# Kernel tuning notes

Hardware: AMD Instinct MI355X
Metric: run time of the kernel (lower is better)

## Reference

```python
"""Hybrid diffusion / flow-matching backbone: 4 interleaved layers over latent tokens with an un-noised context prefix.

Layer i uses token mixer (i mod 2): even layers run bidirectional chunked gated linear attention (GLA), odd layers run multi-head latent attention (MLA, low-rank compressed KV + decoupled 2-D axial rotary key, QK-norm). Every layer is followed by a gated ConvFFN. All sub-layers are pre-RMSNorm + adaLN (shift, scale, gate from SiLU(cond) through a per-layer linear map); latent tokens use c, context tokens use the learned constant c_ctx.

Inputs:  x (BATCH, SEQ, D_MODEL), c (BATCH, D_MODEL), ctx (BATCH, CTX_LEN, D_MODEL), c_ctx (D_MODEL,), plus per-layer weights.
Output:  latent stream (BATCH, SEQ, D_MODEL).
"""
import jax, jax.numpy as jnp
from jax import lax

D_MODEL = 1024
BATCH = 16
SEQ = 4096
DEPTH = 4

GRID_W = 64
CTX_LEN = 256
N_MIXERS = 2
N_GLA_LAYERS = (DEPTH + 1) // 2
N_MLA_LAYERS = DEPTH // 2
EPS = 1e-6

GLA_HEADS = 4
GLA_DK = D_MODEL // 2 // GLA_HEADS
GLA_DV = D_MODEL // GLA_HEADS
GLA_GATE_RANK = 16
GLA_GATE_NORMALIZER = 16.0
GLA_CHUNK = 64
GLA_IN = 2 * GLA_HEADS * GLA_DK + 2 * GLA_HEADS * GLA_DV

MLA_HEADS = 8
MLA_NOPE = 128
MLA_ROPE = 64
MLA_QK = MLA_NOPE + MLA_ROPE
MLA_V = 128
MLA_Q_RANK = 384
MLA_KV_RANK = 256
MLA_DOWN = MLA_Q_RANK + MLA_KV_RANK + MLA_ROPE
ROPE_THETA = 10000.0
ROPE_FREQS = MLA_ROPE // 4
Q_BLOCK = 128

D_FF = 2816
CONV_W = 3


def rmsnorm(x, g):
    xf = x.astype(jnp.float32)
    y = xf * lax.rsqrt(jnp.mean(xf * xf, axis=-1, keepdims=True) + EPS)
    return (y * g.astype(jnp.float32)).astype(x.dtype)


def ada_modulation(cond, w, b):
    m = jax.nn.silu(cond) @ w + b
    return jnp.split(m, 6, axis=-1)


def modulate(x, g, shift, scale):
    return rmsnorm(x, g) * (1 + scale[..., None, :]) + shift[..., None, :]


def axial_rope_tables(length):
    rows = length // GRID_W
    t = jnp.arange(rows * GRID_W)
    row = (t // GRID_W).astype(jnp.float32)
    col = (t % GRID_W).astype(jnp.float32)
    inv = ROPE_THETA ** (-jnp.arange(ROPE_FREQS, dtype=jnp.float32) / ROPE_FREQS)
    ang = jnp.stack([row[:, None] * inv, col[:, None] * inv], axis=1)
    return jnp.cos(ang)[:, None], jnp.sin(ang)[:, None]


def apply_axial_rope(x, cos, sin):
    xr = x.astype(jnp.float32).reshape(*x.shape[:-1], 2, 2, ROPE_FREQS)
    x1, x2 = xr[..., 0, :], xr[..., 1, :]
    out = jnp.stack([x1 * cos - x2 * sin, x1 * sin + x2 * cos], axis=-2)
    return out.reshape(x.shape).astype(x.dtype)


def gla_project(h, w_in):
    B, L, _ = h.shape
    q, k, v, r = jnp.split(h @ w_in, [GLA_HEADS * GLA_DK, 2 * GLA_HEADS * GLA_DK,
                                      2 * GLA_HEADS * GLA_DK + GLA_HEADS * GLA_DV], axis=-1)
    q = q.reshape(B, L, GLA_HEADS, GLA_DK) * (GLA_DK ** -0.5)
    k = k.reshape(B, L, GLA_HEADS, GLA_DK)
    v = v.reshape(B, L, GLA_HEADS, GLA_DV)
    return q, k, v, r


def gla_log_decay(h, w1, w2, b):
    z = ((h @ w1) @ w2 + b).astype(jnp.float32)
    return (jax.nn.log_sigmoid(z) / GLA_GATE_NORMALIZER).reshape(*h.shape[:-1], GLA_HEADS, GLA_DK)


def gla_chunked(q, k, v, g, s0):
    B, L, H, _ = q.shape
    n = L // GLA_CHUNK
    def chunks(a):
        return a.reshape(B, n, GLA_CHUNK, H, a.shape[-1]).astype(jnp.float32)
    qc, kc, vc, gc = chunks(q), chunks(k), chunks(v), chunks(g)
    b = jnp.cumsum(gc, axis=2)
    b_last = b[:, :, -1:]
    q_dec = qc * jnp.exp(b)
    k_intra = kc * jnp.exp(-b)
    k_state = kc * jnp.exp(b_last - b)
    mask = jnp.tril(jnp.ones((GLA_CHUNK, GLA_CHUNK), dtype=bool))
    scores = jnp.where(mask, jnp.einsum('bnthd,bnshd->bnhts', q_dec, k_intra), 0.0)
    o_intra = jnp.einsum('bnhts,bnshv->bnthv', scores, vc)

    def step(S, xs):
        qd, ks, vv, bl = xs
        o = jnp.einsum('bthd,bhdv->bthv', qd, S)
        S = S * jnp.exp(bl)[..., None] + jnp.einsum('bthd,bthv->bhdv', ks, vv)
        return S, o

    xs = (jnp.moveaxis(q_dec, 1, 0), jnp.moveaxis(k_state, 1, 0),
          jnp.moveaxis(vc, 1, 0), jnp.moveaxis(b_last[:, :, 0], 1, 0))
    s_final, o_inter = lax.scan(step, s0.astype(jnp.float32), xs)
    o = o_intra + jnp.moveaxis(o_inter, 0, 1)
    return o.reshape(B, L, H, v.shape[-1]).astype(v.dtype), s_final


def gla_bidirectional(q, k, v, g_fwd, g_bwd, s_fwd0, s_bwd0):
    o_f, s_f = gla_chunked(q, k, v, g_fwd, s_fwd0)
    flip = lambda a: jnp.flip(a, axis=1)
    o_b, s_b = gla_chunked(flip(q), flip(k), flip(v), flip(g_bwd), s_bwd0)
    return o_f + flip(o_b), s_f, s_b


def gla_output(o, r, out_norm, w_out):
    B, L = o.shape[:2]
    o = rmsnorm(o, out_norm).reshape(B, L, GLA_HEADS * GLA_DV)
    return (o * jax.nn.silu(r)) @ w_out


def gla_mixer(h, hc, w_in, gate_w1, gate_w2, gate_b, out_norm, w_out, need_ctx_out):
    B = h.shape[0]
    s0 = jnp.zeros((B, GLA_HEADS, GLA_DK, GLA_DV), jnp.float32)
    qc, kc, vc, rc = gla_project(hc, w_in)
    gfc = gla_log_decay(hc, gate_w1[0], gate_w2[0], gate_b[0])
    gbc = gla_log_decay(hc, gate_w1[1], gate_w2[1], gate_b[1])
    oc, s_fwd, s_bwd = gla_bidirectional(qc, kc, vc, gfc, gbc, s0, s0)
    q, k, v, r = gla_project(h, w_in)
    gf = gla_log_decay(h, gate_w1[0], gate_w2[0], gate_b[0])
    gb = gla_log_decay(h, gate_w1[1], gate_w2[1], gate_b[1])
    o, _, _ = gla_bidirectional(q, k, v, gf, gb, s_fwd, s_bwd)
    out = gla_output(o, r, out_norm, w_out)
    out_c = gla_output(oc, rc, out_norm, w_out) if need_ctx_out else None
    return out, out_c


def split_norm(t, g):
    return jnp.concatenate([rmsnorm(t[..., :MLA_NOPE], g[:MLA_NOPE]),
                            rmsnorm(t[..., MLA_NOPE:], g[MLA_NOPE:])], axis=-1)


def mla_qkv(h, w_down, q_lora_norm, kv_lora_norm, w_uq, w_ukv, q_norm, k_norm, rope, want_q):
    B, L, _ = h.shape
    c_q, c_kv, k_pe = jnp.split(h @ w_down, [MLA_Q_RANK, MLA_Q_RANK + MLA_KV_RANK], axis=-1)
    kv = (rmsnorm(c_kv, kv_lora_norm) @ w_ukv).reshape(B, L, MLA_HEADS, MLA_NOPE + MLA_V)
    k_nope, v = kv[..., :MLA_NOPE], kv[..., MLA_NOPE:]
    k_nope = rmsnorm(k_nope, k_norm[:MLA_NOPE])
    k_pe = rmsnorm(k_pe, k_norm[MLA_NOPE:])[:, :, None, :]
    if rope is not None:
        k_pe = apply_axial_rope(k_pe, *rope)
    k = jnp.concatenate([k_nope, jnp.broadcast_to(k_pe, (B, L, MLA_HEADS, MLA_ROPE))], axis=-1)
    q = None
    if want_q:
        q = split_norm((rmsnorm(c_q, q_lora_norm) @ w_uq).reshape(B, L, MLA_HEADS, MLA_QK), q_norm)
        if rope is not None:
            q = jnp.concatenate([q[..., :MLA_NOPE], apply_axial_rope(q[..., MLA_NOPE:], *rope)], axis=-1)
    return q, k, v


def block_softmax_attention(q, k, v):
    B, L, H, Dh = q.shape
    nb = L // Q_BLOCK
    scale = Dh ** -0.5
    qb = jnp.moveaxis(q.reshape(B, nb, Q_BLOCK, H, Dh), 1, 0)
    def one(qblk):
        s = jnp.einsum('bqhd,bkhd->bhqk', qblk, k).astype(jnp.float32) * scale
        p = jax.nn.softmax(s, axis=-1).astype(v.dtype)
        return jnp.einsum('bhqk,bkhv->bqhv', p, v)
    o = lax.map(one, qb)
    return jnp.moveaxis(o, 0, 1).reshape(B, L, H, v.shape[-1])


def mla_mixer(h, hc, w_down, q_lora_norm, kv_lora_norm, w_uq, w_ukv, q_norm, k_norm, w_out, rope, need_ctx_out):
    B, L, _ = h.shape
    qc, kc, vc = mla_qkv(hc, w_down, q_lora_norm, kv_lora_norm, w_uq, w_ukv, q_norm, k_norm, None, need_ctx_out)
    q, k, v = mla_qkv(h, w_down, q_lora_norm, kv_lora_norm, w_uq, w_ukv, q_norm, k_norm, rope, True)
    o = block_softmax_attention(q, jnp.concatenate([kc, k], axis=1), jnp.concatenate([vc, v], axis=1))
    out = o.reshape(B, L, MLA_HEADS * MLA_V) @ w_out
    out_c = None
    if need_ctx_out:
        oc = block_softmax_attention(qc, kc, vc)
        out_c = oc.reshape(B, hc.shape[1], MLA_HEADS * MLA_V) @ w_out
    return out, out_c


def depthwise_conv3(u, w, b):
    up = jnp.pad(u, ((0, 0), (1, 1), (0, 0)))
    return up[:, :-2] * w[0] + up[:, 1:-1] * w[1] + up[:, 2:] * w[2] + b


def conv_ffn(h, w_up, conv_w, conv_b, w_down):
    u = depthwise_conv3(h @ w_up, conv_w, conv_b)
    a, g = jnp.split(u, 2, axis=-1)
    return (jax.nn.silu(g) * a) @ w_down


def setup_inputs(seed: int = 0) -> dict:
    key = jax.random.key(seed)
    ks = jax.random.split(key, 32)
    nrm = lambda k, shape, s: jax.random.normal(k, shape, jnp.float32) * s
    gain = lambda k, shape: 1.0 + 0.05 * jax.random.normal(k, shape, jnp.float32)
    return {
        'x': nrm(ks[0], (BATCH, SEQ, D_MODEL), 1.0),
        'c': nrm(ks[1], (BATCH, D_MODEL), 1.0),
        'ctx': nrm(ks[2], (BATCH, CTX_LEN, D_MODEL), 1.0),
        'c_ctx': nrm(ks[3], (D_MODEL,), 1.0),
        'w_ada': nrm(ks[4], (DEPTH, D_MODEL, 6 * D_MODEL), 0.5 * D_MODEL ** -0.5),
        'b_ada': nrm(ks[5], (DEPTH, 6 * D_MODEL), 0.02),
        'norm_mix': gain(ks[6], (DEPTH, D_MODEL)),
        'norm_ffn': gain(ks[7], (DEPTH, D_MODEL)),
        'gla_w_in': nrm(ks[8], (N_GLA_LAYERS, D_MODEL, GLA_IN), D_MODEL ** -0.5),
        'gla_gate_w1': nrm(ks[9], (N_GLA_LAYERS, 2, D_MODEL, GLA_GATE_RANK), D_MODEL ** -0.5),
        'gla_gate_w2': nrm(ks[10], (N_GLA_LAYERS, 2, GLA_GATE_RANK, GLA_HEADS * GLA_DK), GLA_GATE_RANK ** -0.5),
        'gla_gate_b': nrm(ks[11], (N_GLA_LAYERS, 2, GLA_HEADS * GLA_DK), 0.1),
        'gla_out_norm': gain(ks[12], (N_GLA_LAYERS, GLA_DV)),
        'gla_w_out': nrm(ks[13], (N_GLA_LAYERS, GLA_HEADS * GLA_DV, D_MODEL), (GLA_HEADS * GLA_DV) ** -0.5),
        'mla_w_down': nrm(ks[14], (N_MLA_LAYERS, D_MODEL, MLA_DOWN), D_MODEL ** -0.5),
        'mla_q_lora_norm': gain(ks[15], (N_MLA_LAYERS, MLA_Q_RANK)),
        'mla_kv_lora_norm': gain(ks[16], (N_MLA_LAYERS, MLA_KV_RANK)),
        'mla_w_uq': nrm(ks[17], (N_MLA_LAYERS, MLA_Q_RANK, MLA_HEADS * MLA_QK), MLA_Q_RANK ** -0.5),
        'mla_w_ukv': nrm(ks[18], (N_MLA_LAYERS, MLA_KV_RANK, MLA_HEADS * (MLA_NOPE + MLA_V)), MLA_KV_RANK ** -0.5),
        'mla_q_norm': gain(ks[19], (N_MLA_LAYERS, MLA_QK)),
        'mla_k_norm': gain(ks[20], (N_MLA_LAYERS, MLA_QK)),
        'mla_w_out': nrm(ks[21], (N_MLA_LAYERS, MLA_HEADS * MLA_V, D_MODEL), (MLA_HEADS * MLA_V) ** -0.5),
        'ffn_w_up': nrm(ks[22], (DEPTH, D_MODEL, 2 * D_FF), D_MODEL ** -0.5),
        'ffn_conv_w': nrm(ks[23], (DEPTH, CONV_W, 2 * D_FF), CONV_W ** -0.5),
        'ffn_conv_b': nrm(ks[24], (DEPTH, 2 * D_FF), 0.02),
        'ffn_w_down': nrm(ks[25], (DEPTH, D_FF, D_MODEL), D_FF ** -0.5),
    }


def reference(x, c, ctx, c_ctx, w_ada, b_ada, norm_mix, norm_ffn,
              gla_w_in, gla_gate_w1, gla_gate_w2, gla_gate_b, gla_out_norm, gla_w_out,
              mla_w_down, mla_q_lora_norm, mla_kv_lora_norm, mla_w_uq, mla_w_ukv,
              mla_q_norm, mla_k_norm, mla_w_out,
              ffn_w_up, ffn_conv_w, ffn_conv_b, ffn_w_down):
    rope = axial_rope_tables(x.shape[1])
    xc = ctx
    for i in range(DEPTH):
        last = i == DEPTH - 1
        j = i // N_MIXERS
        sh1, sc1, g1, sh2, sc2, g2 = ada_modulation(c, w_ada[i], b_ada[i])
        csh1, csc1, cg1, csh2, csc2, cg2 = ada_modulation(c_ctx, w_ada[i], b_ada[i])
        h = modulate(x, norm_mix[i], sh1, sc1)
        hc = modulate(xc, norm_mix[i], csh1, csc1)
        if i % N_MIXERS == 0:
            o, oc = gla_mixer(h, hc, gla_w_in[j], gla_gate_w1[j], gla_gate_w2[j], gla_gate_b[j],
                              gla_out_norm[j], gla_w_out[j], not last)
        else:
            o, oc = mla_mixer(h, hc, mla_w_down[j], mla_q_lora_norm[j], mla_kv_lora_norm[j],
                              mla_w_uq[j], mla_w_ukv[j], mla_q_norm[j], mla_k_norm[j], mla_w_out[j],
                              rope, not last)
        x = x + g1[:, None, :] * o
        x = x + g2[:, None, :] * conv_ffn(modulate(x, norm_ffn[i], sh2, sc2),
                                          ffn_w_up[i], ffn_conv_w[i], ffn_conv_b[i], ffn_w_down[i])
        if not last:
            xc = xc + cg1 * oc
            xc = xc + cg2 * conv_ffn(modulate(xc, norm_ffn[i], csh2, csc2),
                                     ffn_w_up[i], ffn_conv_w[i], ffn_conv_b[i], ffn_w_down[i])
    return x
```

## Files before the change

kernel.hip:

```cpp
#include <hip/hip_runtime.h>
#include <hip/hip_cooperative_groups.h>
#include <cstdio>
#include <cstdint>
namespace cg = cooperative_groups;

#ifndef MK_MULTI
#define MK_MULTI 0
#endif

#define LAS __attribute__((address_space(3)))
#define DI __device__ __forceinline__
typedef unsigned short bf16_t;
typedef short bf16x8 __attribute__((ext_vector_type(8)));
typedef short s16x4 __attribute__((ext_vector_type(4)));
typedef float f32x2 __attribute__((ext_vector_type(2)));
typedef float f32x4 __attribute__((ext_vector_type(4)));
typedef float f32x16 __attribute__((ext_vector_type(16)));
typedef unsigned u32x2 __attribute__((ext_vector_type(2)));
typedef unsigned u32x4 __attribute__((ext_vector_type(4)));

constexpr int DM = 1024, NB = 16, SEQ = 4096, CTXL = 256;
constexpr int TL = NB * SEQ, TC = NB * CTXL, MR = TL + TC;
constexpr int KEYS = CTXL + SEQ;
constexpr int DFF = 2816, DFFH = 1408;
constexpr int NTHREADS = 512;
constexpr int LDS_BYTES = 131072 + 12288;
constexpr int XCH_OFF = 131072;
constexpr int NPH = 41;

constexpr size_t SZ_GIN = 3328ull * 1024 * 2, SZ_SQ = 1024ull * 1024 * 2, SZ_MDOWN = 768ull * 1024 * 2, SZ_MUQ = 1536ull * 384 * 2,
                 SZ_MUKV = 2048ull * 256 * 2, SZ_FUP = 5632ull * 1024 * 2, SZ_FDOWN = 1024ull * 2816 * 2;
constexpr size_t WS_GIN = 0;
constexpr size_t WS_GOUT = WS_GIN + 2 * SZ_GIN;
constexpr size_t WS_MDOWN = WS_GOUT + 2 * SZ_SQ;
constexpr size_t WS_MUQ = WS_MDOWN + 2 * SZ_MDOWN;
constexpr size_t WS_MUKV = WS_MUQ + 2 * SZ_MUQ;
constexpr size_t WS_MOUT = WS_MUKV + 2 * SZ_MUKV;
constexpr size_t WS_FUP = WS_MOUT + 2 * SZ_SQ;
constexpr size_t WS_FDOWN = WS_FUP + 4 * SZ_FUP;
constexpr size_t WS_MOD = WS_FDOWN + 4 * SZ_FDOWN;
constexpr size_t SZ_MOD = 4ull * 17 * 6144 * 4;
constexpr size_t WS_XC = WS_MOD + ((SZ_MOD + 255) / 256) * 256;
constexpr size_t WS_H = WS_XC + (size_t)TC * 1024 * 4;
constexpr size_t WS_R = WS_H + (size_t)MR * 1024 * 2;
constexpr size_t WS_QKVR = WS_R;
constexpr size_t WS_LR = WS_QKVR + (size_t)MR * 3072 * 2;
constexpr size_t WS_OF = WS_LR + (size_t)MR * 32 * 4;
constexpr size_t WS_OB = WS_OF + (size_t)MR * 1024 * 2;
constexpr size_t WS_GLA_END = WS_OB + (size_t)MR * 1024 * 2;
constexpr size_t WS_QRAW = WS_R;
constexpr size_t WS_DN = WS_R;
constexpr size_t WS_CQN = WS_QRAW + (size_t)MR * 1536 * 2;
constexpr size_t WS_CKVN = WS_CQN + (size_t)MR * 384 * 2;
constexpr size_t WS_KB = WS_CKVN + (size_t)MR * 256 * 2;
constexpr size_t WS_VB = WS_KB + (size_t)NB * KEYS * 1536 * 2;
constexpr size_t WS_MLA_END = WS_VB + (size_t)NB * KEYS * 1024 * 2;
constexpr size_t WS_ACT = WS_R;
constexpr size_t WS_HALO = WS_ACT + (size_t)MR * 2816 * 2;
constexpr size_t WS_FFN_END = WS_HALO + 272ull * 22 * 4 * 256 * 4;
constexpr size_t WS_END = WS_GLA_END > WS_MLA_END ? (WS_GLA_END > WS_FFN_END ? WS_GLA_END : WS_FFN_END) : (WS_MLA_END > WS_FFN_END ? WS_MLA_END : WS_FFN_END);
static_assert(WS_END <= (1ull << 30), "workspace over 1 GiB");

struct Params { const float* in[28]; int ph_lo, ph_hi; };

DI unsigned cvt_pk_bf16(float lo, float hi) { unsigned r; asm("v_cvt_pk_bf16_f32 %0, %1, %2" : "=v"(r) : "v"(lo), "v"(hi)); return r; }
DI float bf_lo(unsigned u) { return __uint_as_float(u << 16); }
DI float bf_hi(unsigned u) { return __uint_as_float(u & 0xffff0000u); }
DI bf16_t f2bf(float f) { return (bf16_t)(cvt_pk_bf16(f, 0.f) & 0xffffu); }
DI float wave_sum(float v) {
#pragma unroll
    for (int o = 32; o >= 1; o >>= 1) v += __shfl_xor(v, o);
    return v;
}
DI float silu_f(float v) { return v * __builtin_amdgcn_rcpf(1.0f + __expf(-v)); }
DI int crow(int r, int hi) { return (r & 3) + 8 * (r >> 2) + 4 * hi; }
DI int tid_opq() { int t = threadIdx.x; asm volatile("" : "+v"(t)); return t; }
DI int opq(int i) { asm volatile("" : "+s"(i)); return i; }

namespace pg8 {
constexpr int BM = 256, BK = 64, HALF = 128, HTB = HALF * BK * 2, STAGE_BYTES = 8 * HTB, NXCD = 8, WGM = 8;
DI int lds_byte(int r, int c) { const int st = (r >> 4) * 2 + (c >> 5), rr = r & 15, cc = c & 31, ob = rr * 64 + cc * 2; return st * 1024 + (ob ^ (((ob >> 9) & 1) << 5)); }
DI void stage_rc(int b, int& R, int& C) { const int st = b / 1024, sb = b % 1024, swz = sb ^ (((sb >> 9) & 1) << 5); R = (st >> 1) * 16 + swz / 64; C = (st & 1) * 32 + (swz % 64) / 2; }
DI int perm32(int rho) { const int n = rho >> 4, i = rho & 15; return 8 * (i >> 2) + 4 * n + (i & 3); }
struct Unit { int pm, pn; };
struct Gemm { const bf16_t* A; const bf16_t* Bt; int M, N, K, lda, ldb; };
struct StaticOrder {
    int nM, nN, nwg, G, c;
    DI void init(int M, int N, int G_, int c_) { nM = M / BM; nN = N / BM; nwg = nM * nN; G = G_; c = c_; }
    DI bool next(int i, Unit& u) const {
        const long L = (long)i * G + c; if (L >= nwg) return false;
        int wgid = (int)L; { const int q = nwg / NXCD, r = nwg % NXCD, xcd = wgid % NXCD, off = wgid / NXCD; wgid = (xcd < r ? xcd * (q + 1) : r * (q + 1) + (xcd - r) * q) + off; }
        const int nig = WGM * nN, gid = wgid / nig, fm = gid * WGM, gsz = (nM - fm) < WGM ? (nM - fm) : WGM;
        u.pm = fm + ((wgid % nig) % gsz); u.pn = (wgid % nig) / gsz; return true;
    }
};

template <class Epi, int KIND>
DI void gemm_phase(LAS unsigned char* lds, const Gemm g, const StaticOrder& S, const Epi& E) {
    constexpr bool perm = Epi::template perm_of<KIND>();
    const int tid = tid_opq(), wid = __builtin_amdgcn_readfirstlane(tid >> 6), lane = tid & 63, wr = wid >> 2, wc = wid & 3, fr = lane & 15, fq = lane >> 4;
    const int K = g.K, nt = K / BK;
    unsigned voffA[2], voffB[2];
#pragma unroll
    for (int i = 0; i < 2; ++i) { int R, C; stage_rc(tid * 16 + i * 8192, R, C); const int Rb = perm ? ((R & ~31) + perm32(R & 31)) : R;
        voffA[i] = (unsigned)(R * g.lda + C) * 2u; voffB[i] = (unsigned)(Rb * g.ldb + C) * 2u; }
    const size_t kstep = (size_t)(BK * 2);
    const size_t hstepA = (size_t)HALF * g.lda * 2, hstepB = (size_t)HALF * g.ldb * 2;
    const size_t tstepA = 2 * hstepA, tstepB = 2 * hstepB;
    const unsigned ldsw = (unsigned)wid * 1024u;
    const int aoff = lds_byte(wr * 64 + fr, fq * 8), boff = lds_byte(wc * 32 + fr, fq * 8);
#define PG8_SA(b, h) (((b) * 2 + (h)) * HTB)
#define PG8_SB(b, h) ((4 + (b) * 2 + (h)) * HTB)
#define PG8_STAGE(bufoff, gbase, voff) do { _Pragma("unroll") for (int _i = 0; _i < 2; ++_i) \
        __builtin_amdgcn_global_load_lds((const unsigned*)((const char*)(gbase) + (voff)[_i]), (LAS unsigned*)(lds + (bufoff) + ldsw + _i * 8192), 16, 0, 0); } while (0)
#define PG8_LDA(dst, b, h) do { _Pragma("unroll") for (int m = 0; m < 4; ++m) _Pragma("unroll") for (int k = 0; k < 2; ++k) dst[m][k] = *(const LAS bf16x8*)(lds + PG8_SA(b, h) + aoff + m * 2048 + k * 1024); } while (0)
#define PG8_LDB(dst, b, h) do { _Pragma("unroll") for (int n = 0; n < 2; ++n) _Pragma("unroll") for (int k = 0; k < 2; ++k) dst[n][k] = *(const LAS bf16x8*)(lds + PG8_SB(b, h) + boff + n * 2048 + k * 1024); } while (0)
#define PG8_MMA(ai, bj, At, Bt) do { __builtin_amdgcn_s_setprio(1); _Pragma("unroll") for (int m = 0; m < 4; ++m) _Pragma("unroll") for (int n = 0; n < 2; ++n) _Pragma("unroll") for (int k = 0; k < 2; ++k) \
        acc[ai][bj][m][n] = __builtin_amdgcn_mfma_f32_16x16x32_bf16(Bt[n][k], At[m][k], acc[ai][bj][m][n], 0, 0, 0); __builtin_amdgcn_s_setprio(0); } while (0)
#define PG8_WAIT_V(n) asm volatile("s_waitcnt vmcnt(" #n ")" ::: "memory")
#define PG8_WAIT_L(n) asm volatile("s_waitcnt lgkmcnt(" #n ")" ::: "memory")
#define PG8_BAR __builtin_amdgcn_s_barrier()
#define PG8_SCHED __builtin_amdgcn_sched_barrier(0)
    Unit cur, nxt; int ui = 0;
    if (!S.next(0, cur)) return;
    f32x4 acc[2][2][4][2];
#pragma unroll
    for (int a = 0; a < 2; ++a)
#pragma unroll
        for (int b = 0; b < 2; ++b)
#pragma unroll
            for (int m = 0; m < 4; ++m)
#pragma unroll
                for (int n = 0; n < 2; ++n) acc[a][b][m][n] = (f32x4){0.f, 0.f, 0.f, 0.f};
    bf16x8 At[4][2], B0[2][2], B1[2][2];
    const char* cA = (const char*)g.A + (size_t)cur.pm * tstepA; const char* cB = (const char*)g.Bt + (size_t)cur.pn * tstepB;
    PG8_STAGE(PG8_SB(0, 0), cB, voffB); PG8_STAGE(PG8_SA(0, 0), cA, voffA); PG8_STAGE(PG8_SB(0, 1), cB + hstepB, voffB); PG8_STAGE(PG8_SA(0, 1), cA + hstepA, voffA);
    if (wr == 1) PG8_BAR;
    PG8_WAIT_V(4); PG8_BAR;
    PG8_STAGE(PG8_SB(1, 0), cB + kstep, voffB); PG8_STAGE(PG8_SA(1, 0), cA + kstep, voffA); PG8_STAGE(PG8_SB(1, 1), cB + hstepB + kstep, voffB);
    PG8_WAIT_V(6); PG8_BAR;
    for (;;) {
        const bool has_next = S.next(ui + 1, nxt);
        const char* nA = has_next ? (const char*)g.A + (size_t)nxt.pm * tstepA : cA; const char* nB = has_next ? (const char*)g.Bt + (size_t)nxt.pn * tstepB : cB;
        for (int t = 0; t < nt; t += 2) {
            const bool last = (t == nt - 2);
            const char* a1 = cA + (size_t)(t + 1) * kstep;
            const char* a2 = last ? nA : cA + (size_t)(t + 2) * kstep; const char* b2 = last ? nB : cB + (size_t)(t + 2) * kstep;
            const char* a3 = a2 + kstep; const char* b3 = b2 + kstep;
            PG8_LDB(B0, 0, 0); PG8_SCHED; PG8_LDA(At, 0, 0); PG8_STAGE(PG8_SA(1, 1), a1 + hstepA, voffA);
            PG8_WAIT_L(8); PG8_BAR; PG8_WAIT_L(0); PG8_MMA(0, 0, At, B0); PG8_BAR; PG8_SCHED;
            PG8_LDB(B1, 0, 1); PG8_STAGE(PG8_SB(0, 0), b2, voffB);
            PG8_BAR; PG8_WAIT_L(0); PG8_MMA(0, 1, At, B1); PG8_BAR;
            PG8_LDA(At, 0, 1); PG8_STAGE(PG8_SA(0, 0), a2, voffA);
            PG8_BAR; PG8_WAIT_L(0); PG8_MMA(1, 0, At, B0); PG8_BAR; PG8_SCHED;
            PG8_STAGE(PG8_SB(0, 1), b2 + hstepB, voffB);
            PG8_WAIT_V(6); PG8_BAR; PG8_MMA(1, 1, At, B1); PG8_BAR;
            PG8_LDB(B0, 1, 0); PG8_SCHED; PG8_LDA(At, 1, 0); PG8_STAGE(PG8_SA(0, 1), a2 + hstepA, voffA);
            PG8_WAIT_L(8); PG8_BAR; PG8_WAIT_L(0); PG8_MMA(0, 0, At, B0); PG8_BAR; PG8_SCHED;
            PG8_LDB(B1, 1, 1); PG8_STAGE(PG8_SB(1, 0), b3, voffB);
            PG8_BAR; PG8_WAIT_L(0); PG8_MMA(0, 1, At, B1); PG8_BAR;
            PG8_LDA(At, 1, 1); PG8_STAGE(PG8_SA(1, 0), a3, voffA);
            PG8_BAR; PG8_WAIT_L(0); PG8_MMA(1, 0, At, B0); PG8_BAR; PG8_SCHED;
            PG8_STAGE(PG8_SB(1, 1), b3 + hstepB, voffB);
            PG8_WAIT_V(6); PG8_BAR; PG8_MMA(1, 1, At, B1); PG8_BAR;
        }
        E.template run<KIND>(acc, cur, wr, wc, fr, fq);
        if (!has_next) break;
#pragma unroll
        for (int a = 0; a < 2; ++a)
#pragma unroll
            for (int b = 0; b < 2; ++b)
#pragma unroll
                for (int m = 0; m < 4; ++m)
#pragma unroll
                    for (int n = 0; n < 2; ++n) acc[a][b][m][n] = (f32x4){0.f, 0.f, 0.f, 0.f};
        cur = nxt; cA = nA; cB = nB; ++ui;
    }
    PG8_WAIT_V(0);
    if (wr == 0) PG8_BAR;
    PG8_BAR;
#undef PG8_SA
#undef PG8_SB
#undef PG8_STAGE
#undef PG8_LDA
#undef PG8_LDB
#undef PG8_MMA
#undef PG8_WAIT_V
#undef PG8_WAIT_L
#undef PG8_BAR
#undef PG8_SCHED
}
}

enum { EPI_BF16 = 0, EPI_GLA_IN = 1, EPI_RESID = 2, EPI_UKV = 3, EPI_FFN_UP = 4 };
DI float dpp_ror1(float v) { return __int_as_float(__builtin_amdgcn_update_dpp(0, __float_as_int(v), 0x121, 0xf, 0xf, false)); }
DI float dpp_ror15(float v) { return __int_as_float(__builtin_amdgcn_update_dpp(0, __float_as_int(v), 0x12F, 0xf, 0xf, false)); }
struct Epi {
    int ldc; LAS float* xch;
    void* q0; void* q1; void* q2; void* q3; void* q4;
    static DI f32x4 ror1_4(f32x4 v) { float a, b, c, d;
        asm volatile("s_nop 1\n\tv_mov_b32_dpp %0, %4 row_ror:1 row_mask:0xf bank_mask:0xf\n\tv_mov_b32_dpp %1, %5 row_ror:1 row_mask:0xf bank_mask:0xf\n\tv_mov_b32_dpp %2, %6 row_ror:1 row_mask:0xf bank_mask:0xf\n\tv_mov_b32_dpp %3, %7 row_ror:1 row_mask:0xf bank_mask:0xf"
                     : "=&v"(a), "=&v"(b), "=&v"(c), "=&v"(d) : "v"(v[0]), "v"(v[1]), "v"(v[2]), "v"(v[3]));
        return (f32x4){a, b, c, d}; }
    static DI f32x2 ror1_2(f32x2 v) { float a, b;
        asm volatile("s_nop 1\n\tv_mov_b32_dpp %0, %2 row_ror:1 row_mask:0xf bank_mask:0xf\n\tv_mov_b32_dpp %1, %3 row_ror:1 row_mask:0xf bank_mask:0xf" : "=&v"(a), "=&v"(b) : "v"(v[0]), "v"(v[1]));
        return (f32x2){a, b}; }
    static DI f32x2 ror15_2(f32x2 v) { float a, b;
        asm volatile("s_nop 1\n\tv_mov_b32_dpp %0, %2 row_ror:15 row_mask:0xf bank_mask:0xf\n\tv_mov_b32_dpp %1, %3 row_ror:15 row_mask:0xf bank_mask:0xf" : "=&v"(a), "=&v"(b) : "v"(v[0]), "v"(v[1]));
        return (f32x2){a, b}; }
    static DI f32x4 ror15_4(f32x4 v) { float a, b, c, d;
        asm volatile("s_nop 1\n\tv_mov_b32_dpp %0, %4 row_ror:15 row_mask:0xf bank_mask:0xf\n\tv_mov_b32_dpp %1, %5 row_ror:15 row_mask:0xf bank_mask:0xf\n\tv_mov_b32_dpp %2, %6 row_ror:15 row_mask:0xf bank_mask:0xf\n\tv_mov_b32_dpp %3, %7 row_ror:15 row_mask:0xf bank_mask:0xf"
                     : "=&v"(a), "=&v"(b), "=&v"(c), "=&v"(d) : "v"(v[0]), "v"(v[1]), "v"(v[2]), "v"(v[3]));
        return (f32x4){a, b, c, d}; }
    DI void ffn_up(const f32x4 (&acc)[2][2][4][2], const pg8::Unit& u, int wr, int wc, int fr, int fq) const {
        bf16_t* O = (bf16_t*)q0; const float* cw = (const float*)q1; const float* cb = (const float*)q2; float* halo = (float*)q3;
        const int cl = wc * 32 + 8 * fq;
#define XW(ST, TB, BJ, V0, V1) do { LAS float* xp_ = xch + ((((ST) + 1) * 2 + (TB)) * 2 + (BJ)) * 128 + cl; *(LAS f32x4*)xp_ = (V0); *(LAS f32x4*)(xp_ + 4) = (V1); } while (0)
        if (fr == 0) { XW(wr, 0, 0, acc[0][0][0][0], acc[0][0][0][1]); XW(wr, 0, 1, acc[0][1][0][0], acc[0][1][0][1]); XW(2 + wr, 0, 0, acc[1][0][0][0], acc[1][0][0][1]); XW(2 + wr, 0, 1, acc[1][1][0][0], acc[1][1][0][1]); }
        if (fr == 15) { XW(wr, 1, 0, acc[0][0][3][0], acc[0][0][3][1]); XW(wr, 1, 1, acc[0][1][3][0], acc[0][1][3][1]); XW(2 + wr, 1, 0, acc[1][0][3][0], acc[1][0][3][1]); XW(2 + wr, 1, 1, acc[1][1][3][0], acc[1][1][3][1]); }
        { const f32x4 zz = (f32x4){0.f, 0.f, 0.f, 0.f}; if (fr == 0 && wr == 0) { XW(-1, 1, 0, zz, zz); XW(-1, 1, 1, zz, zz); } if (fr == 15 && wr == 1) { XW(4, 0, 0, zz, zz); XW(4, 0, 1, zz, zz); } }
#undef XW
        {
            float* hp = halo + (size_t)(u.pm * 22 + u.pn) * 4 * 256 + cl;
            if (wr == 0 && fr < 2) { float* h2 = hp + fr * 256; *(f32x4*)h2 = acc[0][0][0][0]; *(f32x4*)(h2 + 4) = acc[0][0][0][1]; *(f32x4*)(h2 + 128) = acc[0][1][0][0]; *(f32x4*)(h2 + 132) = acc[0][1][0][1]; }
            if (wr == 1 && fr >= 14) { float* h2 = hp + (fr - 12) * 256; *(f32x4*)h2 = acc[1][0][3][0]; *(f32x4*)(h2 + 4) = acc[1][0][3][1]; *(f32x4*)(h2 + 128) = acc[1][1][3][0]; *(f32x4*)(h2 + 132) = acc[1][1][3][1]; }
        }
        asm volatile("s_waitcnt lgkmcnt(0)" ::: "memory"); __builtin_amdgcn_s_barrier(); asm volatile("" ::: "memory"); __builtin_amdgcn_s_barrier(); asm volatile("" ::: "memory");
        const int rowt = u.pm * 256 + wr * 64 + fr;
        const bool f0 = fr == 0, f15 = fr == 15;
        f32x2 sg[2][4][4];
#define SILU2(v) (f32x2){silu_f(v[0]), silu_f(v[1])}
#define H2(V, HH) __builtin_shufflevector(V, V, 2 * (HH), 2 * (HH) + 1)
#define CONV_GROUP(BJ, Q, AI, OP) do { \
            const int st = 2 * (AI) + wr; \
            const f32x2 pb = *(const LAS f32x2*)(xch + (((st) * 2 + 1) * 2 + (BJ)) * 128 + cl + 2 * (Q)); \
            const f32x2 nb = *(const LAS f32x2*)(xch + (((st + 2) * 2 + 0) * 2 + (BJ)) * 128 + cl + 2 * (Q)); \
            const f32x2 c0 = H2(acc[AI][BJ][0][(Q) >> 1], (Q) & 1), c1 = H2(acc[AI][BJ][1][(Q) >> 1], (Q) & 1), c2 = H2(acc[AI][BJ][2][(Q) >> 1], (Q) & 1), c3 = H2(acc[AI][BJ][3][(Q) >> 1], (Q) & 1); \
            const f32x2 R0 = ror1_2(c0), L0 = ror15_2(c0), L1 = ror15_2(c1); \
            { const f32x2 v = w0 * (f0 ? pb : R0) + w1 * c0 + w2 * (f15 ? L1 : L0) + bb; OP(sg[AI][0][Q], v); } \
            __builtin_amdgcn_sched_barrier(0); \
            const f32x2 R1 = ror1_2(c1), L2 = ror15_2(c2); \
            { const f32x2 v = w0 * (f0 ? R0 : R1) + w1 * c1 + w2 * (f15 ? L2 : L1) + bb; OP(sg[AI][1][Q], v); } \
            __builtin_amdgcn_sched_barrier(0); \
            const f32x2 R2 = ror1_2(c2), L3 = ror15_2(c3); \
            { const f32x2 v = w0 * (f0 ? R1 : R2) + w1 * c2 + w2 * (f15 ? L3 : L2) + bb; OP(sg[AI][2][Q], v); } \
            __builtin_amdgcn_sched_barrier(0); \
            const f32x2 R3 = ror1_2(c3); \
            { const f32x2 v = w0 * (f0 ? R2 : R3) + w1 * c3 + w2 * (f15 ? nb : L3) + bb; OP(sg[AI][3][Q], v); } \
            __builtin_amdgcn_sched_barrier(0); } while (0)
#define OP_G(dst, v) dst = SILU2(v)
#define OP_A(dst, v) dst *= v
#define CONV_W(BJ, Q) const int ch = (BJ) * 2816 + u.pn * 128 + cl + 2 * (Q); \
            const f32x2 w0 = *(const f32x2*)(cw + ch), w1 = *(const f32x2*)(cw + 5632 + ch), w2 = *(const f32x2*)(cw + 2 * 5632 + ch), bb = *(const f32x2*)(cb + ch);
        { CONV_W(1, 0) CONV_GROUP(1, 0, 0, OP_G); CONV_GROUP(1, 0, 1, OP_G); }
        { CONV_W(1, 1) CONV_GROUP(1, 1, 0, OP_G); CONV_GROUP(1, 1, 1, OP_G); }
        { CONV_W(1, 2) CONV_GROUP(1, 2, 0, OP_G); CONV_GROUP(1, 2, 1, OP_G); }
        { CONV_W(1, 3) CONV_GROUP(1, 3, 0, OP_G); CONV_GROUP(1, 3, 1, OP_G); }
        { CONV_W(0, 0) CONV_GROUP(0, 0, 0, OP_A); CONV_GROUP(0, 0, 1, OP_A); }
        { CONV_W(0, 1) CONV_GROUP(0, 1, 0, OP_A); CONV_GROUP(0, 1, 1, OP_A); }
        { CONV_W(0, 2) CONV_GROUP(0, 2, 0, OP_A); CONV_GROUP(0, 2, 1, OP_A); }
        { CONV_W(0, 3) CONV_GROUP(0, 3, 0, OP_A); CONV_GROUP(0, 3, 1, OP_A); }
#undef CONV_W
#undef CONV_GROUP
#undef OP_G
#undef OP_A
#undef SILU2
#undef H2
#define ST16(AI, MM) do { u32x4 w_; w_.x = cvt_pk_bf16(sg[AI][MM][0][0], sg[AI][MM][0][1]); w_.y = cvt_pk_bf16(sg[AI][MM][1][0], sg[AI][MM][1][1]); w_.z = cvt_pk_bf16(sg[AI][MM][2][0], sg[AI][MM][2][1]); w_.w = cvt_pk_bf16(sg[AI][MM][3][0], sg[AI][MM][3][1]); \
            *(u32x4*)(O + (size_t)(rowt + (AI) * 128 + (MM) * 16) * 2816 + u.pn * 128 + cl) = w_; } while (0)
        ST16(0, 0); ST16(0, 1); ST16(0, 2); ST16(0, 3); ST16(1, 0); ST16(1, 1); ST16(1, 2); ST16(1, 3);
#undef ST16
    }
    template <int K> static constexpr bool perm_of() { return K != EPI_RESID; }
    template <int kind> DI void run(const f32x4 (&acc)[2][2][4][2], const pg8::Unit& u, int wr, int wc, int fr, int fq) const {
        asm volatile("" : "+v"(fr), "+v"(fq));
        if constexpr (kind == EPI_FFN_UP) { ffn_up(acc, u, wr, wc, fr, fq); return; }
        if constexpr (kind == EPI_RESID) {
            const float* base_l = (const float*)q0; const float* base_c = (const float*)q1; float* out_l = (float*)q2; float* out_c = (float*)q3; const float* gate = (const float*)q4;
            const int bidx = u.pm < 256 ? (u.pm >> 4) : 16;
            const float* gv = gate + (size_t)bidx * 6144;
            const float* bp = u.pm < 256 ? base_l + (size_t)u.pm * 256 * 1024 : base_c + (size_t)(u.pm - 256) * 256 * 1024;
            float* op = u.pm < 256 ? out_l + (size_t)u.pm * 256 * 1024 : out_c + (size_t)(u.pm - 256) * 256 * 1024;
            const int col0 = u.pn * 256 + wc * 32 + 4 * fq;
            f32x4 gt[2][2];
#pragma unroll
            for (int bj = 0; bj < 2; ++bj)
#pragma unroll
                for (int n = 0; n < 2; ++n) gt[bj][n] = *(const f32x4*)(gv + col0 + bj * 128 + n * 16);
#pragma unroll
            for (int ai = 0; ai < 2; ++ai)
#pragma unroll
                for (int m = 0; m < 4; ++m) {
                    const size_t off = (size_t)(ai * 128 + wr * 64 + m * 16 + fr) * 1024 + col0;
#pragma unroll
                    for (int bj = 0; bj < 2; ++bj)
#pragma unroll
                        for (int n = 0; n < 2; ++n) {
                            const f32x4 bs = *(const f32x4*)(bp + off + bj * 128 + n * 16);
                            *(f32x4*)(op + off + bj * 128 + n * 16) = bs + gt[bj][n] * acc[ai][bj][m][n];
                        }
                }
            return;
        } else {
        bf16_t* O = (bf16_t*)q0; float* lr = (float*)q1; bf16_t* KB = (bf16_t*)q0; bf16_t* VB = (bf16_t*)q1;
        const int rowt = u.pm * 256 + wr * 64 + fr;
#pragma unroll
        for (int ai = 0; ai < 2; ++ai)
#pragma unroll
            for (int m = 0; m < 4; ++m) {
                const int row = rowt + ai * 128 + m * 16;
#pragma unroll
                for (int bj = 0; bj < 2; ++bj) {
                    f32x4 v0 = acc[ai][bj][m][0], v1 = acc[ai][bj][m][1];
                    const int cin = bj * 128 + wc * 32 + 8 * fq;
                    if constexpr (kind == EPI_GLA_IN) {
                        if (u.pn == 12) {
                            if (bj == 0 && wc == 0) { float* lp = lr + (size_t)row * 32 + 8 * fq; *(f32x4*)lp = v0; *(f32x4*)(lp + 4) = v1; }
                            continue;
                        }
                        if (u.pn < 2) { v0 *= 0.08838834764831845f; v1 *= 0.08838834764831845f; }
                    }
                    u32x4 w; w.x = cvt_pk_bf16(v0[0], v0[1]); w.y = cvt_pk_bf16(v0[2], v0[3]); w.z = cvt_pk_bf16(v1[0], v1[1]); w.w = cvt_pk_bf16(v1[2], v1[3]);
                    if constexpr (kind == EPI_UKV) {
                        int key;
                        if (u.pm < 256) { const int b = u.pm >> 4; key = b * KEYS + CTXL + (row - b * SEQ); }
                        else { const int b = u.pm - 256; key = b * KEYS + (row - TL - b * CTXL); }
                        const int cc = wc * 32 + 8 * fq;
                        if (bj == 0) *(u32x4*)(KB + (size_t)key * 1536 + u.pn * 192 + cc) = w;
                        else *(u32x4*)(VB + (size_t)key * 1024 + u.pn * 128 + cc) = w;
                    } else {
                        *(u32x4*)(O + (size_t)row * ldc + u.pn * 256 + cin) = w;
                    }
                }
            }
        }
    }
};

DI void prep_phase(const Params& p, LAS unsigned char* lds) {
    const int tid = tid_opq();
    unsigned char* ws = (unsigned char*)p.in[opq(27)];
    LAS float* tl = (LAS float*)lds;
    const float* in_c = p.in[opq(1)]; const float* in_cctx = p.in[opq(3)]; const float* in_wada = p.in[opq(4)]; const float* in_bada = p.in[opq(5)];
    const float* in_gin = p.in[opq(8)]; const float* in_w1 = p.in[opq(9)]; const float* in_gout = p.in[opq(13)]; const float* in_mdown = p.in[opq(14)];
    const float* in_uq = p.in[opq(17)]; const float* in_ukv = p.in[opq(18)]; const float* in_mout = p.in[opq(21)]; const float* in_fup = p.in[opq(22)]; const float* in_fdown = p.in[opq(25)];
    constexpr int T0 = 1536, T2 = 512, T3 = 352, T4 = 288, T5 = 256, T6 = 512, T7 = 5632, T8 = 2816;
    constexpr int NTILE = T0 + T2 + T3 + T4 + T5 + T6 + T7 + T8;
    for (int t = blockIdx.x; t < NTILE; t += gridDim.x) {
        const float* src; int N, k0, n0, ld; bf16_t* dst;
        int q = t;
        if (q < T0) { const int j = q / 768, r = q % 768, kt = r / 48, nt = r % 48; src = in_gin + (size_t)j * 1024 * 3072; N = 3072; k0 = kt * 64; n0 = nt * 64;
            dst = (bf16_t*)(ws + WS_GIN + j * SZ_GIN) + (size_t)n0 * 1024 + k0; ld = 1024; }
        else if ((q -= T0) < T2) { const int j = q / 256, r = q % 256, kt = r / 16, nt = r % 16; src = in_gout + (size_t)j * 1024 * 1024; N = 1024; k0 = kt * 64; n0 = nt * 64;
            dst = (bf16_t*)(ws + WS_GOUT + j * SZ_SQ) + (size_t)n0 * 1024 + k0; ld = 1024; }
        else if ((q -= T2) < T3) { const int j = q / 176, r = q % 176, kt = r / 11, nt = r % 11; src = in_mdown + (size_t)j * 1024 * 704; N = 704; k0 = kt * 64; n0 = nt * 64;
            dst = (bf16_t*)(ws + WS_MDOWN + j * SZ_MDOWN) + (size_t)n0 * 1024 + k0; ld = 1024; }
        else if ((q -= T3) < T4) { const int j = q / 144, r = q % 144, kt = r / 24, nt = r % 24; src = in_uq + (size_t)j * 384 * 1536; N = 1536; k0 = kt * 64; n0 = nt * 64;
            dst = (bf16_t*)(ws + WS_MUQ + j * SZ_MUQ) + (size_t)n0 * 384 + k0; ld = 384; }
        else if ((q -= T4) < T5) { const int j = q / 128, r = q % 128, kt = r / 32, nt = r % 32; src = in_ukv + (size_t)j * 256 * 2048; N = 2048; k0 = kt * 64; n0 = nt * 64;
            dst = (bf16_t*)(ws + WS_MUKV + j * SZ_MUKV) + (size_t)n0 * 256 + k0; ld = 256; }
        else if ((q -= T5) < T6) { const int j = q / 256, r = q % 256, kt = r / 16, nt = r % 16; src = in_mout + (size_t)j * 1024 * 1024; N = 1024; k0 = kt * 64; n0 = nt * 64;
            dst = (bf16_t*)(ws + WS_MOUT + j * SZ_SQ) + (size_t)n0 * 1024 + k0; ld = 1024; }
        else if ((q -= T6) < T7) { const int i = q / 1408, r = q % 1408, kt = r / 88, nt = r % 88; src = in_fup + (size_t)i * 1024 * 5632; N = 5632; k0 = kt * 64; n0 = nt * 64;
            const int isg = n0 >= DFF ? 1 : 0, cc = n0 - isg * DFF, drow = (cc >> 7) * 256 + isg * 128 + (cc & 127);
            dst = (bf16_t*)(ws + WS_FUP + (size_t)i * SZ_FUP) + (size_t)drow * 1024 + k0; ld = 1024; }
        else { q -= T7; const int i = q / 704, r = q % 704, kt = r / 16, nt = r % 16; src = in_fdown + (size_t)i * 2816 * 1024; N = 1024; k0 = kt * 64; n0 = nt * 64;
            dst = (bf16_t*)(ws + WS_FDOWN + (size_t)i * SZ_FDOWN) + (size_t)n0 * 2816 + k0; ld = 2816; }
#pragma unroll
        for (int i = 0; i < 8; ++i) { const int r = (tid >> 6) + 8 * i, c = tid & 63; tl[c * 65 + r] = src[(size_t)(k0 + r) * N + n0 + c]; }
        __syncthreads();
#pragma unroll
        for (int i = 0; i < 4; ++i) { const int rr = (tid >> 5) + 16 * i, c2 = (tid & 31) * 2; const float a = tl[rr * 65 + c2], b = tl[rr * 65 + c2 + 1];
            *(unsigned*)(dst + (size_t)rr * ld + c2) = cvt_pk_bf16(a, b); }
        __syncthreads();
    }
    const int gtid = blockIdx.x * NTHREADS + tid, gstride = gridDim.x * NTHREADS;
    for (int idx = gtid; idx < 65536; idx += gstride) {
        const int k = idx & 1023, r = (idx >> 10) & 15, dir = (idx >> 14) & 1, j = idx >> 15;
        const float v = in_w1[((size_t)(j * 2 + dir) * 1024 + k) * 16 + r];
        ((bf16_t*)(ws + WS_GIN + j * SZ_GIN))[(size_t)(3072 + dir * 16 + r) * 1024 + k] = f2bf(v);
    }
    for (int idx = gtid; idx < 2 * 114688; idx += gstride) { const int j = idx / 114688, o = idx % 114688; ((unsigned*)(ws + WS_GIN + j * SZ_GIN + 3104ull * 1024 * 2))[o] = 0u; }
    for (int idx = gtid; idx < 2 * 32768; idx += gstride) { const int j = idx / 32768, o = idx % 32768; ((unsigned*)(ws + WS_MDOWN + j * SZ_MDOWN + 704ull * 1024 * 2))[o] = 0u; }
    LAS float* sl = (LAS float*)lds;
    LAS float* red = (LAS float*)(lds + 81920);
    __syncthreads();
    for (int idx = tid; idx < 17 * 1024; idx += NTHREADS) { const int r = idx >> 10, k = idx & 1023; const float v = r < 16 ? in_c[r * 1024 + k] : in_cctx[k]; sl[k * 20 + r] = v / (1.0f + __expf(-v)); }
    __syncthreads();
    float* mod = (float*)(ws + WS_MOD);
    for (int it = blockIdx.x; it < 384; it += gridDim.x) {
        const int layer = it / 96, n0 = (it % 96) * 64, nn = tid & 63, ks = tid >> 6;
        const float* W = in_wada + (size_t)layer * 1024 * 6144 + n0 + nn;
        float acc[17];
#pragma unroll
        for (int r = 0; r < 17; ++r) acc[r] = 0.f;
        for (int kk = 0; kk < 128; ++kk) {
            const int k = ks * 128 + kk; const float w = W[(size_t)k * 6144];
            const f32x4 s0 = *(const LAS f32x4*)(sl + k * 20), s1 = *(const LAS f32x4*)(sl + k * 20 + 4), s2 = *(const LAS f32x4*)(sl + k * 20 + 8), s3 = *(const LAS f32x4*)(sl + k * 20 + 12);
            const float s16 = sl[k * 20 + 16];
#pragma unroll
            for (int j = 0; j < 4; ++j) { acc[j] += s0[j] * w; acc[4 + j] += s1[j] * w; acc[8 + j] += s2[j] * w; acc[12 + j] += s3[j] * w; }
            acc[16] += s16 * w;
        }
#pragma unroll
        for (int r = 0; r < 17; ++r) red[(ks * 17 + r) * 64 + nn] = acc[r];
        __syncthreads();
        for (int o = tid; o < 17 * 64; o += NTHREADS) { const int r = o >> 6, c = o & 63; float s = in_bada[layer * 6144 + n0 + c];
#pragma unroll
            for (int k8 = 0; k8 < 8; ++k8) s += red[(k8 * 17 + r) * 64 + c];
            mod[(size_t)(layer * 17 + r) * 6144 + n0 + c] = s; }
        __syncthreads();
    }
}

DI void norm_phase(const float* xl, const float* xc, const float* gain, const float* modl, int sh_off, int sc_off, bf16_t* h) {
    const int tid = tid_opq(), wave = tid >> 6, lane = tid & 63;
    for (int row = blockIdx.x * 8 + wave; row < MR; row += gridDim.x * 8) {
        const float* src = row < TL ? xl + (size_t)row * 1024 : xc + (size_t)(row - TL) * 1024;
        const float* mb = modl + (size_t)(row < TL ? (row >> 12) : 16) * 6144;
        f32x4 v[4]; float ss = 0.f;
#pragma unroll
        for (int i = 0; i < 4; ++i) { v[i] = *(const f32x4*)(src + i * 256 + lane * 4); ss += v[i][0] * v[i][0] + v[i][1] * v[i][1] + v[i][2] * v[i][2] + v[i][3] * v[i][3]; }
        ss = wave_sum(ss);
        const float rstd = rsqrtf(ss * (1.0f / 1024.0f) + 1e-6f);
#pragma unroll
        for (int i = 0; i < 4; ++i) {
            const int c = i * 256 + lane * 4;
            const f32x4 g = *(const f32x4*)(gain + c), sc = *(const f32x4*)(mb + sc_off + c), sh = *(const f32x4*)(mb + sh_off + c);
            const f32x4 y = (v[i] * rstd * g) * (sc + 1.0f) + sh;
            u32x2 w; w.x = cvt_pk_bf16(y[0], y[1]); w.y = cvt_pk_bf16(y[2], y[3]);
            *(u32x2*)(h + (size_t)row * 1024 + c) = w;
        }
    }
}

DI void scan_phase(const bf16_t* qkvr, const float* lr, const float* w2, const float* gb, bf16_t* of, bf16_t* ob, LAS unsigned char* lds) {
    constexpr int QD = 0, KI = 17408, KST = 34816, VT = 53248, ST = 71680, PP = 106496, LRS = 115712, SEG = 123904, BL = 128000;
    const int tid = tid_opq(), wave = __builtin_amdgcn_readfirstlane(tid >> 6), lane = tid & 63;
    const int l31 = lane & 31, lh = lane >> 5, l15 = lane & 15, lq = lane >> 4;
    for (int item = blockIdx.x; item < 256; item += gridDim.x) {
        const int b = item >> 4, dir = (item >> 3) & 1, h = (item >> 1) & 3, dvh = item & 1;
        bf16_t* obuf = dir ? ob : of;
        const int d0 = 2 * lane;
        float w2r[16][2];
#pragma unroll
        for (int r = 0; r < 16; ++r) { const f32x2 t = *(const f32x2*)(w2 + (size_t)(dir * 16 + r) * 512 + h * 128 + d0); w2r[r][0] = t.x; w2r[r][1] = t.y; }
        const f32x2 gbias = *(const f32x2*)(gb + dir * 512 + h * 128 + d0);
        f32x16 Sacc[2];
#pragma unroll
        for (int i = 0; i < 16; ++i) { Sacc[0][i] = 0.f; Sacc[1][i] = 0.f; }
        __syncthreads();
        for (int o = tid; o < 34816 / 16; o += NTHREADS) *(LAS u32x4*)(lds + ST + o * 16) = (u32x4){0u, 0u, 0u, 0u};
        unsigned qv[8], kv[8], vv[8]; f32x4 lrv = (f32x4){0.f, 0.f, 0.f, 0.f};
        const int qcol = h * 128 + d0, kcol = 512 + h * 128 + d0, vcol = 1024 + h * 256 + dvh * 128 + d0;
#define SCAN_ROWBASE(c, rb, sg) do { if (dir == 0) { sg = 1; rb = (c) < 4 ? TL + b * CTXL + (c) * 64 : b * SEQ + ((c) - 4) * 64; } \
                                     else { sg = -1; rb = (c) < 4 ? TL + b * CTXL + 255 - (c) * 64 : b * SEQ + 4095 - ((c) - 4) * 64; } } while (0)
#define SCAN_LOAD(c) do { int rb_, sg_; SCAN_ROWBASE(c, rb_, sg_); \
        _Pragma("unroll") for (int i = 0; i < 8; ++i) { const size_t ro = (size_t)(rb_ + sg_ * (wave * 8 + i)) * 3072; \
            qv[i] = *(const unsigned*)(qkvr + ro + qcol); kv[i] = *(const unsigned*)(qkvr + ro + kcol); vv[i] = *(const unsigned*)(qkvr + ro + vcol); } \
        if (tid < 256) lrv = *(const f32x4*)(lr + (size_t)(rb_ + sg_ * (tid >> 2)) * 32 + dir * 16 + (tid & 3) * 4); } while (0)
        SCAN_LOAD(0);
        if (tid < 256) *(LAS f32x4*)(lds + LRS + (tid >> 2) * 64 + (tid & 3) * 16) = lrv;
        __syncthreads();
        for (int c = 0; c < 68; ++c) {
            int rowbase, sgn; SCAN_ROWBASE(c, rowbase, sgn);
            const LAS float* lrs = (const LAS float*)(lds + LRS + (c & 1) * 4096);
            float bl0[8], bl1[8]; float cum0 = 0.f, cum1 = 0.f;
#pragma unroll
            for (int i = 0; i < 8; ++i) {
                const int s = wave * 8 + i;
                float z0 = gbias.x, z1 = gbias.y;
#pragma unroll
                for (int r4 = 0; r4 < 4; ++r4) { const f32x4 lv = *(const LAS f32x4*)(lrs + s * 16 + r4 * 4);
#pragma unroll
                    for (int j = 0; j < 4; ++j) { z0 += lv[j] * w2r[r4 * 4 + j][0]; z1 += lv[j] * w2r[r4 * 4 + j][1]; } }
                const float g0 = (fminf(z0, 0.f) - __logf(1.0f + __expf(-fabsf(z0)))) * 0.0625f;
                const float g1 = (fminf(z1, 0.f) - __logf(1.0f + __expf(-fabsf(z1)))) * 0.0625f;
                cum0 += g0; cum1 += g1; bl0[i] = cum0; bl1[i] = cum1;
            }
            *(LAS f32x2*)(lds + SEG + (wave * 128 + d0) * 4) = (f32x2){cum0, cum1};
            __syncthreads();
            float off0 = 0.f, off1 = 0.f, tot0 = 0.f, tot1 = 0.f;
#pragma unroll
            for (int w = 0; w < 8; ++w) { const f32x2 t = *(const LAS f32x2*)(lds + SEG + (w * 128 + d0) * 4); tot0 += t.x; tot1 += t.y; if (w < wave) { off0 += t.x; off1 += t.y; } }
            if (wave == 0) *(LAS f32x2*)(lds + BL + d0 * 4) = (f32x2){tot0, tot1};
            {
                unsigned ks0[4], ks1[4], vt0[4], vt1[4];
#pragma unroll
                for (int i = 0; i < 8; ++i) {
                    const int s = wave * 8 + i;
                    const float b0 = off0 + bl0[i], b1 = off1 + bl1[i];
                    const float q0 = bf_lo(qv[i]), q1 = bf_hi(qv[i]), k0 = bf_lo(kv[i]), k1 = bf_hi(kv[i]);
                    *(LAS unsigned*)(lds + QD + s * 272 + d0 * 2) = cvt_pk_bf16(q0 * __expf(b0), q1 * __expf(b1));
                    *(LAS unsigned*)(lds + KI + s * 272 + d0 * 2) = cvt_pk_bf16(k0 * __expf(-b0), k1 * __expf(-b1));
                    const float e0 = k0 * __expf(tot0 - b0), e1 = k1 * __expf(tot1 - b1);
                    if (i & 1) { ks0[i >> 1] = (ks0[i >> 1] & 0xffffu) | (cvt_pk_bf16(0.f, e0) & 0xffff0000u); ks1[i >> 1] = (ks1[i >> 1] & 0xffffu) | (cvt_pk_bf16(0.f, e1) & 0xffff0000u);
                                 vt0[i >> 1] = (vt0[i >> 1] & 0xffffu) | (vv[i] << 16); vt1[i >> 1] = (vt1[i >> 1] & 0xffffu) | (vv[i] & 0xffff0000u); }
                    else { ks0[i >> 1] = cvt_pk_bf16(e0, 0.f) & 0xffffu; ks1[i >> 1] = cvt_pk_bf16(e1, 0.f) & 0xffffu; vt0[i >> 1] = vv[i] & 0xffffu; vt1[i >> 1] = vv[i] >> 16; }
                }
                *(LAS u32x4*)(lds + KST + d0 * 144 + wave * 16) = (u32x4){ks0[0], ks0[1], ks0[2], ks0[3]};
                *(LAS u32x4*)(lds + KST + (d0 + 1) * 144 + wave * 16) = (u32x4){ks1[0], ks1[1], ks1[2], ks1[3]};
                *(LAS u32x4*)(lds + VT + d0 * 144 + wave * 16) = (u32x4){vt0[0], vt0[1], vt0[2], vt0[3]};
                *(LAS u32x4*)(lds + VT + (d0 + 1) * 144 + wave * 16) = (u32x4){vt1[0], vt1[1], vt1[2], vt1[3]};
            }
            __syncthreads();
            if (c + 1 < 68) SCAN_LOAD(c + 1);
            {
                const int t0 = 16 * (wave >> 1);
#pragma unroll
                for (int j = 0; j < 2; ++j) {
                    const int s0 = 16 * ((wave & 1) * 2 + j);
                    f32x4 a4 = (f32x4){0.f, 0.f, 0.f, 0.f};
#pragma unroll
                    for (int kk = 0; kk < 4; ++kk) {
                        const bf16x8 af = *(const LAS bf16x8*)(lds + QD + (t0 + l15) * 272 + (kk * 32 + 8 * lq) * 2);
                        const bf16x8 bf = *(const LAS bf16x8*)(lds + KI + (s0 + l15) * 272 + (kk * 32 + 8 * lq) * 2);
                        a4 = __builtin_amdgcn_mfma_f32_16x16x32_bf16(af, bf, a4, 0, 0, 0);
                    }
                    const int s = s0 + l15;
#pragma unroll
                    for (int r = 0; r < 4; ++r) { const int t = t0 + 4 * lq + r; *(LAS bf16_t*)(lds + PP + t * 144 + s * 2) = f2bf(s <= t ? a4[r] : 0.f); }
                }
            }
            __syncthreads();
            {
                const int tq = wave >> 2, vq = wave & 3;
                f32x16 oacc;
#pragma unroll
                for (int i = 0; i < 16; ++i) oacc[i] = 0.f;
#pragma unroll
                for (int kk = 0; kk < 8; ++kk) {
                    const bf16x8 af = *(const LAS bf16x8*)(lds + QD + (32 * tq + l31) * 272 + (kk * 16 + 8 * lh) * 2);
                    const bf16x8 bf = *(const LAS bf16x8*)(lds + ST + (32 * vq + l31) * 272 + (kk * 16 + 8 * lh) * 2);
                    oacc = __builtin_amdgcn_mfma_f32_32x32x16_bf16(af, bf, oacc, 0, 0, 0);
                }
#pragma unroll
                for (int kk = 0; kk < 4; ++kk) {
                    const bf16x8 af = *(const LAS bf16x8*)(lds + PP + (32 * tq + l31) * 144 + (kk * 16 + 8 * lh) * 2);
                    const bf16x8 bf = *(const LAS bf16x8*)(lds + VT + (32 * vq + l31) * 144 + (kk * 16 + 8 * lh) * 2);
                    oacc = __builtin_amdgcn_mfma_f32_32x32x16_bf16(af, bf, oacc, 0, 0, 0);
                }
                const int ocol = h * 256 + dvh * 128 + 32 * vq + l31;
#pragma unroll
                for (int r = 0; r < 16; ++r) { const int t = 32 * tq + crow(r, lh); obuf[(size_t)(rowbase + sgn * t) * 1024 + ocol] = f2bf(oacc[r]); }
            }
            {
                const int vq = wave & 3;
#pragma unroll
                for (int j = 0; j < 2; ++j) {
                    const int dq = 2 * (wave >> 2) + j;
#pragma unroll
                    for (int r = 0; r < 16; ++r) Sacc[j][r] *= __expf(*(const LAS float*)(lds + BL + (32 * dq + crow(r, lh)) * 4));
#pragma unroll
                    for (int kk = 0; kk < 4; ++kk) {
                        const bf16x8 af = *(const LAS bf16x8*)(lds + KST + (32 * dq + l31) * 144 + (kk * 16 + 8 * lh) * 2);
                        const bf16x8 bf = *(const LAS bf16x8*)(lds + VT + (32 * vq + l31) * 144 + (kk * 16 + 8 * lh) * 2);
                        Sacc[j] = __builtin_amdgcn_mfma_f32_32x32x16_bf16(af, bf, Sacc[j], 0, 0, 0);
                    }
                }
            }
            if (tid < 256) *(LAS f32x4*)(lds + LRS + ((c + 1) & 1) * 4096 + (tid >> 2) * 64 + (tid & 3) * 16) = lrv;
            __syncthreads();
            {
                const int vq = wave & 3;
#pragma unroll
                for (int j = 0; j < 2; ++j) {
                    const int dq = 2 * (wave >> 2) + j;
#pragma unroll
                    for (int g = 0; g < 4; ++g) {
                        u32x2 w; w.x = cvt_pk_bf16(Sacc[j][4 * g], Sacc[j][4 * g + 1]); w.y = cvt_pk_bf16(Sacc[j][4 * g + 2], Sacc[j][4 * g + 3]);
                        *(LAS u32x2*)(lds + ST + (32 * vq + l31) * 272 + (32 * dq + 8 * g + 4 * lh) * 2) = w;
                    }
                }
            }
        }
#undef SCAN_LOAD
#undef SCAN_ROWBASE
    }
    __syncthreads();
}

DI void glapost_phase(const bf16_t* of, const bf16_t* ob, const bf16_t* qkvr, const float* onorm, bf16_t* a) {
    const int tid = tid_opq(), wave = tid >> 6, lane = tid & 63;
    const int c0 = lane * 16;
    for (int row = blockIdx.x * 8 + wave; row < MR; row += gridDim.x * 8) {
        const u32x4 f0 = *(const u32x4*)(of + (size_t)row * 1024 + c0), f1 = *(const u32x4*)(of + (size_t)row * 1024 + c0 + 8);
        const u32x4 b0 = *(const u32x4*)(ob + (size_t)row * 1024 + c0), b1 = *(const u32x4*)(ob + (size_t)row * 1024 + c0 + 8);
        const u32x4 r0 = *(const u32x4*)(qkvr + (size_t)row * 3072 + 2048 + c0), r1 = *(const u32x4*)(qkvr + (size_t)row * 3072 + 2048 + c0 + 8);
        float o[16], rr[16];
#pragma unroll
        for (int j = 0; j < 4; ++j) {
            o[2 * j] = bf_lo(f0[j]) + bf_lo(b0[j]); o[2 * j + 1] = bf_hi(f0[j]) + bf_hi(b0[j]);
            o[8 + 2 * j] = bf_lo(f1[j]) + bf_lo(b1[j]); o[8 + 2 * j + 1] = bf_hi(f1[j]) + bf_hi(b1[j]);
            rr[2 * j] = bf_lo(r0[j]); rr[2 * j + 1] = bf_hi(r0[j]); rr[8 + 2 * j] = bf_lo(r1[j]); rr[8 + 2 * j + 1] = bf_hi(r1[j]);
        }
        float ss = 0.f;
#pragma unroll
        for (int j = 0; j < 16; ++j) ss += o[j] * o[j];
        ss += __shfl_xor(ss, 1); ss += __shfl_xor(ss, 2); ss += __shfl_xor(ss, 4); ss += __shfl_xor(ss, 8);
        const float rstd = rsqrtf(ss * (1.0f / 256.0f) + 1e-6f);
        const float* gn = onorm + (c0 & 255);
        unsigned w[8];
#pragma unroll
        for (int j = 0; j < 8; ++j) {
            const float y0 = o[2 * j] * rstd * gn[2 * j] * silu_f(rr[2 * j]), y1 = o[2 * j + 1] * rstd * gn[2 * j + 1] * silu_f(rr[2 * j + 1]);
            w[j] = cvt_pk_bf16(y0, y1);
        }
        *(u32x4*)(a + (size_t)row * 1024 + c0) = (u32x4){w[0], w[1], w[2], w[3]};
        *(u32x4*)(a + (size_t)row * 1024 + c0 + 8) = (u32x4){w[4], w[5], w[6], w[7]};
    }
}

DI void rope_cs(int tpos, int lane, float& cs, float& sn) {
    const int f = lane & 15; const int pos = (lane >> 5) ? (tpos & 63) : (tpos >> 6);
    const float inv = exp2f(-(float)f * (13.287712379549449f / 16.0f));
    const float ang = (float)pos * inv;
    const float kf = rintf(ang * 0.15915494309189535f);
    float r = fmaf(-kf, 6.2831854820251465f, ang); r = fmaf(-kf, -1.7484556000744883e-7f, r);
    cs = __cosf(r); sn = __sinf(r);
}
DI float rope_apply(float y, int lane, float cs, float sn) {
    const float pr = __shfl_xor(y, 16);
    return (lane & 16) ? (pr * sn + y * cs) : (y * cs - pr * sn);
}
DI int key_of_row(int row) {
    if (row < TL) { const int b = row >> 12; return b * KEYS + CTXL + (row & 4095); }
    const int rc = row - TL; const int b = rc >> 8; return b * KEYS + (rc & 255);
}

DI void mlamid_phase(const bf16_t* dn, const float* qln, const float* kvln, const float* knorm, bf16_t* cqn, bf16_t* ckvn, bf16_t* KB) {
    const int tid = tid_opq(), wave = tid >> 6, lane = tid & 63;
    for (int row = blockIdx.x * 8 + wave; row < MR; row += gridDim.x * 8) {
        const bf16_t* src = dn + (size_t)row * 768;
        unsigned q[3]; float ss = 0.f;
#pragma unroll
        for (int i = 0; i < 3; ++i) { q[i] = *(const unsigned*)(src + i * 128 + 2 * lane); const float a = bf_lo(q[i]), b = bf_hi(q[i]); ss += a * a + b * b; }
        ss = wave_sum(ss);
        float rstd = rsqrtf(ss * (1.0f / 384.0f) + 1e-6f);
#pragma unroll
        for (int i = 0; i < 3; ++i) { const int c = i * 128 + 2 * lane; *(unsigned*)(cqn + (size_t)row * 384 + c) = cvt_pk_bf16(bf_lo(q[i]) * rstd * qln[c], bf_hi(q[i]) * rstd * qln[c + 1]); }
        const u32x2 kvv = *(const u32x2*)(src + 384 + 4 * lane);
        const float k0 = bf_lo(kvv.x), k1 = bf_hi(kvv.x), k2 = bf_lo(kvv.y), k3 = bf_hi(kvv.y);
        ss = wave_sum(k0 * k0 + k1 * k1 + k2 * k2 + k3 * k3);
        rstd = rsqrtf(ss * (1.0f / 256.0f) + 1e-6f);
        { const f32x4 g = *(const f32x4*)(kvln + 4 * lane); u32x2 w; w.x = cvt_pk_bf16(k0 * rstd * g[0], k1 * rstd * g[1]); w.y = cvt_pk_bf16(k2 * rstd * g[2], k3 * rstd * g[3]);
          *(u32x2*)(ckvn + (size_t)row * 256 + 4 * lane) = w; }
        const float x = __uint_as_float(((unsigned)src[640 + lane]) << 16);
        ss = wave_sum(x * x);
        rstd = rsqrtf(ss * (1.0f / 64.0f) + 1e-6f);
        float y = x * rstd * knorm[128 + lane];
        if (row < TL) { float cs, sn; rope_cs(row & 4095, lane, cs, sn); y = rope_apply(y, lane, cs, sn); }
        const bf16_t yb = f2bf(y);
        bf16_t* kd = KB + (size_t)key_of_row(row) * 1536 + 128 + lane;
#pragma unroll
        for (int hh = 0; hh < 8; ++hh) kd[hh * 192] = yb;
    }
}

DI void qkprep_phase(bf16_t* Q, bf16_t* KB, const float* qnorm, const float* knorm) {
    const int tid = tid_opq(), wave = tid >> 6, lane = tid & 63;
    const float qn0 = qnorm[2 * lane], qn1 = qnorm[2 * lane + 1], qnr = qnorm[128 + lane];
    const float kn0 = knorm[2 * lane], kn1 = knorm[2 * lane + 1];
    for (int row = blockIdx.x * 8 + wave; row < MR; row += gridDim.x * 8) {
        float cs = 1.f, sn = 0.f;
        const bool lat = row < TL;
        if (lat) rope_cs(row & 4095, lane, cs, sn);
        bf16_t* qr = Q + (size_t)row * 1536;
        bf16_t* kr = KB + (size_t)key_of_row(row) * 1536;
#pragma unroll
        for (int hh = 0; hh < 8; ++hh) {
            const unsigned qa = *(const unsigned*)(qr + hh * 192 + 2 * lane);
            const float xr = __uint_as_float(((unsigned)qr[hh * 192 + 128 + lane]) << 16);
            const unsigned ka = *(const unsigned*)(kr + hh * 192 + 2 * lane);
            const float a0 = bf_lo(qa), a1 = bf_hi(qa), c0 = bf_lo(ka), c1 = bf_hi(ka);
            const float s1 = wave_sum(a0 * a0 + a1 * a1), s2 = wave_sum(xr * xr), s3 = wave_sum(c0 * c0 + c1 * c1);
            const float r1 = rsqrtf(s1 * (1.0f / 128.0f) + 1e-6f), r2 = rsqrtf(s2 * (1.0f / 64.0f) + 1e-6f), r3 = rsqrtf(s3 * (1.0f / 128.0f) + 1e-6f);
            *(unsigned*)(qr + hh * 192 + 2 * lane) = cvt_pk_bf16(a0 * r1 * qn0, a1 * r1 * qn1);
            float y = xr * r2 * qnr;
            if (lat) y = rope_apply(y, lane, cs, sn);
            qr[hh * 192 + 128 + lane] = f2bf(y);
            *(unsigned*)(kr + hh * 192 + 2 * lane) = cvt_pk_bf16(c0 * r3 * kn0, c1 * r3 * kn1);
        }
    }
}

namespace att {
constexpr int DQK = 192, DV = 128, NW = 8, QBLK = 32, KVBLK = 64;
constexpr int LDQ = 1536, LDK = 1536, LDV = 1024, LDO = 1024;
constexpr float SCALE = 0.07216878364870322f;
constexpr float THR = 8.f;
constexpr size_t SHM_V = KVBLK * DV * 2, SHM_K = KVBLK * DQK * 2;
#define KSWZ(row, colB) ((row) * 384 + ((colB) ^ ((((row) >> 1) & 7) << 4)))
#define SBAR() __builtin_amdgcn_sched_barrier(0)
DI unsigned cvtpk(float lo, float hi) { unsigned r; asm volatile("v_cvt_pk_bf16_f32 %0, %1, %2" : "=v"(r) : "v"(lo), "v"(hi)); return r; }
DI void partialSM(f32x16& p0, f32x16& p1, float& m_reg, float& mn, float& alpha) {
    constexpr float C = SCALE * 1.4426950408889634f;
    float pmax = p0[0];
#pragma unroll
    for (int r = 1; r < 16; ++r) pmax = fmaxf(pmax, p0[r]);
#pragma unroll
    for (int r = 0; r < 16; ++r) pmax = fmaxf(pmax, p1[r]);
    { auto rr = __builtin_amdgcn_permlane32_swap(__float_as_uint(pmax), __float_as_uint(pmax), false, false);
      pmax = fmaxf(__uint_as_float(rr[0]), __uint_as_float(rr[1])); }
    if (__builtin_expect(__all(pmax - m_reg <= THR / SCALE), 1)) { mn = m_reg; alpha = 1.f; }
    else { mn = fmaxf(m_reg, pmax); alpha = __builtin_amdgcn_exp2f((m_reg - mn) * C); m_reg = mn; }
    const float mnC = -mn * C;
#pragma unroll
    for (int r = 0; r < 16; ++r) p0[r] = fmaf(p0[r], C, mnC);
#pragma unroll
    for (int r = 0; r < 16; ++r) p1[r] = fmaf(p1[r], C, mnC);
#pragma unroll
    for (int r = 0; r < 16; ++r) p0[r] = __builtin_amdgcn_exp2f(p0[r]);
}
DI void finishSM(f32x16& p0, f32x16& p1, float alpha, float& l_reg, bf16x8& pa0, bf16x8& pa1, bf16x8& pa2, bf16x8& pa3) {
#pragma unroll
    for (int r = 0; r < 16; ++r) p1[r] = __builtin_amdgcn_exp2f(p1[r]);
    float ps = 0;
#pragma unroll
    for (int r = 0; r < 16; ++r) ps += p0[r];
#pragma unroll
    for (int r = 0; r < 16; ++r) ps += p1[r];
    { auto rr = __builtin_amdgcn_permlane32_swap(__float_as_uint(ps), __float_as_uint(ps), false, false);
      ps = __uint_as_float(rr[0]) + __uint_as_float(rr[1]); }
    l_reg = l_reg * alpha + ps;
#define PK4(P, BASE, OUT) do { unsigned a0 = cvtpk(P[BASE + 0], P[BASE + 1]), a1 = cvtpk(P[BASE + 2], P[BASE + 3]);   \
    unsigned b0 = cvtpk(P[BASE + 4], P[BASE + 5]), b1 = cvtpk(P[BASE + 6], P[BASE + 7]);                              \
    auto r0 = __builtin_amdgcn_permlane32_swap(a0, b0, false, false); auto r1 = __builtin_amdgcn_permlane32_swap(a1, b1, false, false); \
    u32x4 w = {r0[0], r1[0], r0[1], r1[1]}; OUT = *reinterpret_cast<bf16x8*>(&w); } while (0)
    PK4(p0, 0, pa0); PK4(p0, 8, pa1); PK4(p1, 0, pa2); PK4(p1, 8, pa3);
#undef PK4
}
DI void qkt(f32x16& p0, f32x16& p1, const char* Ks, const bf16x8* qr, int r32, int hi) {
#pragma unroll
    for (int r = 0; r < 16; ++r) { p0[r] = 0.f; p1[r] = 0.f; }
#pragma unroll
    for (int d0 = 0; d0 < 12; ++d0) { const int cb = (d0 * 16 + hi * 8) * 2;
        const bf16x8 b0 = *reinterpret_cast<const bf16x8*>(Ks + KSWZ(r32, cb));
        const bf16x8 b1 = *reinterpret_cast<const bf16x8*>(Ks + KSWZ(32 + r32, cb));
        p0 = __builtin_amdgcn_mfma_f32_32x32x16_bf16(b0, qr[d0], p0, 0, 0, 0);
        p1 = __builtin_amdgcn_mfma_f32_32x32x16_bf16(b1, qr[d0], p1, 0, 0, 0); }
}
DI int v_st(int k, int c) { const int kk = (k & ~0xC) | ((k & 4) << 1) | ((k & 8) >> 1); return ((kk >> 3) * 4 + (c >> 5)) * 512 + ((kk & 7) * 32 + (c & 31)) * 2; }
DI int v_rd_base(int lane) { return ((lane & 3) << 3) | (((lane >> 2) & 3) << 6) | (((lane >> 4) & 1) << 5) | (((lane >> 5) & 1) << 8); }
constexpr int v_rd_off(int d0, int ks, int half) { return d0 * 512 + ks * 4096 + half * 2048; }
template <int OFF> DI s16x4 tr_read(int vb) { s16x4 r; asm volatile("ds_read_b64_tr_b16 %0, %1 offset:%2" : "=&v"(r) : "v"(vb), "i"(OFF) : "memory"); return r; }
template <int D0> DI void pv_one(f32x16& od, int vb, bf16x8 pa0, bf16x8 pa1, bf16x8 pa2, bf16x8 pa3) {
    const s16x4 l0 = tr_read<v_rd_off(D0, 0, 0)>(vb), h0 = tr_read<v_rd_off(D0, 0, 1)>(vb), l1 = tr_read<v_rd_off(D0, 1, 0)>(vb), h1 = tr_read<v_rd_off(D0, 1, 1)>(vb);
    const s16x4 l2 = tr_read<v_rd_off(D0, 2, 0)>(vb), h2 = tr_read<v_rd_off(D0, 2, 1)>(vb), l3 = tr_read<v_rd_off(D0, 3, 0)>(vb), h3 = tr_read<v_rd_off(D0, 3, 1)>(vb);
    asm volatile("s_waitcnt lgkmcnt(0)" ::: "memory"); SBAR();
#define PK(L, H) (bf16x8){L[0], L[1], L[2], L[3], H[0], H[1], H[2], H[3]}
    od = __builtin_amdgcn_mfma_f32_32x32x16_bf16(pa0, PK(l0, h0), od, 0, 0, 0);
    od = __builtin_amdgcn_mfma_f32_32x32x16_bf16(pa1, PK(l1, h1), od, 0, 0, 0);
    od = __builtin_amdgcn_mfma_f32_32x32x16_bf16(pa2, PK(l2, h2), od, 0, 0, 0);
    od = __builtin_amdgcn_mfma_f32_32x32x16_bf16(pa3, PK(l3, h3), od, 0, 0, 0);
#undef PK
}
DI void pv_d0(f32x16* o, int vb, bf16x8 pa0, bf16x8 pa1, bf16x8 pa2, bf16x8 pa3) {
    pv_one<0>(o[0], vb, pa0, pa1, pa2, pa3); pv_one<1>(o[1], vb, pa0, pa1, pa2, pa3); pv_one<2>(o[2], vb, pa0, pa1, pa2, pa3); pv_one<3>(o[3], vb, pa0, pa1, pa2, pa3);
}
DI void attn_body(const bf16_t* __restrict__ Qb, const bf16_t* __restrict__ Kh, const bf16_t* __restrict__ Vh, bf16_t* __restrict__ Ob, int seq, char* lds) {
    const int tid = tid_opq(), wid = tid >> 6, lane = tid & 63, r32 = lane & 31, hi = lane >> 5;
    char* V_lds = lds; char* K_lds = lds + 2 * SHM_V;
    float* wsf = (float*)(lds + 2 * SHM_V + 2 * SHM_K) + wid * 64; float* li_l = wsf; float* al_l = wsf + 32;
    float m_reg = -1e30f, l_reg = 0; f32x16 o[4]; bf16x8 qr[12];
#pragma unroll
    for (int d = 0; d < 4; ++d)
#pragma unroll
        for (int r = 0; r < 16; ++r) o[d][r] = 0.f;
    const bf16_t* Qw = Qb + (long)(wid * QBLK + r32) * LDQ + hi * 8;
#pragma unroll
    for (int d0 = 0; d0 < 12; ++d0) qr[d0] = *reinterpret_cast<const bf16x8*>(Qw + d0 * 16);
    const int sr = tid >> 4, sc = (tid & 15) * 8, vst0 = v_st(sr, sc), vst1 = v_st(32 + sr, sc);
    const int pr = tid >> 3, pc = 128 + (tid & 7) * 8;
    const int vb0 = (int)(uintptr_t)V_lds + v_rd_base(lane);
    bf16x8 vs0, vs1, ks0, ks1, kp;
#define SLOAD(k0) do { vs0 = *reinterpret_cast<const bf16x8*>(&Vh[(long)((k0) + sr) * LDV + sc]); vs1 = *reinterpret_cast<const bf16x8*>(&Vh[(long)((k0) + 32 + sr) * LDV + sc]); \
    ks0 = *reinterpret_cast<const bf16x8*>(&Kh[(long)((k0) + sr) * LDK + sc]); ks1 = *reinterpret_cast<const bf16x8*>(&Kh[(long)((k0) + 32 + sr) * LDK + sc]); \
    kp = *reinterpret_cast<const bf16x8*>(&Kh[(long)((k0) + pr) * LDK + pc]); } while (0)
#define SWRITE(b) do { *(bf16x8*)(V_lds + (b) * SHM_V + vst0) = vs0; *(bf16x8*)(V_lds + (b) * SHM_V + vst1) = vs1; \
    *(bf16x8*)(K_lds + (b) * SHM_K + KSWZ(sr, sc * 2)) = ks0; *(bf16x8*)(K_lds + (b) * SHM_K + KSWZ(32 + sr, sc * 2)) = ks1; \
    *(bf16x8*)(K_lds + (b) * SHM_K + KSWZ(pr, pc * 2)) = kp; } while (0)
#define RESC(a) do { if (__any((a) < 1.f)) { if (hi == 0) al_l[r32] = (a); asm volatile("s_waitcnt lgkmcnt(0)" ::: "memory"); \
    _Pragma("unroll") for (int d = 0; d < 4; ++d) _Pragma("unroll") for (int r = 0; r < 16; ++r) o[d][r] *= al_l[crow(r, hi)]; } } while (0)
    f32x16 p0, p1; float mn, al; bf16x8 pa0, pa1, pa2, pa3; const int NT = seq / KVBLK;
    SLOAD(0); asm volatile("s_waitcnt vmcnt(0)" ::: "memory"); SWRITE(0); __syncthreads();
    for (int j = 0; j < NT; ++j) {
        const int cb = j & 1;
        if (j + 1 < NT) SLOAD((j + 1) * KVBLK);
        SBAR(); qkt(p0, p1, K_lds + cb * SHM_K, qr, r32, hi);
        partialSM(p0, p1, m_reg, mn, al);
        finishSM(p0, p1, al, l_reg, pa0, pa1, pa2, pa3);
        RESC(al); SBAR();
        pv_d0(o, vb0 + cb * (int)SHM_V, pa0, pa1, pa2, pa3);
        if (j + 1 < NT) { asm volatile("s_waitcnt vmcnt(0)" ::: "memory"); SWRITE(cb ^ 1); }
        __syncthreads();
    }
    if (hi == 0) li_l[r32] = l_reg; asm volatile("s_waitcnt lgkmcnt(0)" ::: "memory");
    float rli[16];
#pragma unroll
    for (int r = 0; r < 16; ++r) rli[r] = __builtin_amdgcn_rcpf(li_l[crow(r, hi)]);
    bf16_t* Ow = Ob + (long)(wid * QBLK) * LDO;
#pragma unroll
    for (int r = 0; r < 16; ++r) { const int orow = crow(r, hi);
#pragma unroll
        for (int d0 = 0; d0 < 4; ++d0) Ow[(long)orow * LDO + d0 * 32 + r32] = f2bf(o[d0][r] * rli[r]); }
#undef SLOAD
#undef SWRITE
#undef RESC
}
#undef KSWZ
#undef SBAR
}

DI void attn_phase(const bf16_t* Q, const bf16_t* KB, const bf16_t* VB, bf16_t* O, char* lds) {
    for (int it = blockIdx.x; it < 2048 + 128; it += gridDim.x) {
        int b, h, qrow0, seq;
        if (it < 2048) { b = it >> 7; h = (it >> 4) & 7; qrow0 = b * SEQ + (it & 15) * 256; seq = KEYS; }
        else { const int j = it - 2048; b = j >> 3; h = j & 7; qrow0 = TL + b * CTXL; seq = CTXL; }
        att::attn_body(Q + (size_t)qrow0 * 1536 + h * 192, KB + (size_t)b * KEYS * 1536 + h * 192, VB + (size_t)b * KEYS * 1024 + h * 128,
                       O + (size_t)qrow0 * 1024 + h * 128, seq, lds);
        __syncthreads();
    }
}

DI void fixup_phase(const float* halo, const float* cw, const float* cb, bf16_t* act) {
    const int gtid = blockIdx.x * NTHREADS + tid_opq(), gstride = gridDim.x * NTHREADS;
    for (int idx = gtid; idx < 272 * 22 * 64; idx += gstride) {
        const int c4 = (idx & 31) * 4, which = (idx >> 5) & 1, t = idx >> 6, pn = t % 22, pm = t / 22;
        const float* hp = halo + (size_t)(pm * 22 + pn) * 4 * 256;
        const bool sfirst = pm >= 256 || (pm & 15) == 0, slast = pm >= 256 || (pm & 15) == 15;
        const f32x4 z4 = (f32x4){0.f, 0.f, 0.f, 0.f};
        f32x4 pa, pg, ca, cg_, na, ng; int row;
        if (which == 0) { row = pm * 256;
            if (sfirst) { pa = z4; pg = z4; } else { const float* q = halo + (size_t)((pm - 1) * 22 + pn) * 4 * 256 + 3 * 256; pa = *(const f32x4*)(q + c4); pg = *(const f32x4*)(q + 128 + c4); }
            ca = *(const f32x4*)(hp + c4); cg_ = *(const f32x4*)(hp + 128 + c4); na = *(const f32x4*)(hp + 256 + c4); ng = *(const f32x4*)(hp + 256 + 128 + c4);
        } else { row = pm * 256 + 255;
            pa = *(const f32x4*)(hp + 2 * 256 + c4); pg = *(const f32x4*)(hp + 2 * 256 + 128 + c4); ca = *(const f32x4*)(hp + 3 * 256 + c4); cg_ = *(const f32x4*)(hp + 3 * 256 + 128 + c4);
            if (slast) { na = z4; ng = z4; } else { const float* q = halo + (size_t)((pm + 1) * 22 + pn) * 4 * 256; na = *(const f32x4*)(q + c4); ng = *(const f32x4*)(q + 128 + c4); }
        }
        const int ch = pn * 128 + c4;
        const f32x4 w0a = *(const f32x4*)(cw + ch), w1a = *(const f32x4*)(cw + 5632 + ch), w2a = *(const f32x4*)(cw + 2 * 5632 + ch), ba = *(const f32x4*)(cb + ch);
        const f32x4 w0g = *(const f32x4*)(cw + 2816 + ch), w1g = *(const f32x4*)(cw + 5632 + 2816 + ch), w2g = *(const f32x4*)(cw + 2 * 5632 + 2816 + ch), bg = *(const f32x4*)(cb + 2816 + ch);
        const f32x4 av = w0a * pa + w1a * ca + w2a * na + ba, gv = w0g * pg + w1g * cg_ + w2g * ng + bg;
        u32x2 w; w.x = cvt_pk_bf16(silu_f(gv[0]) * av[0], silu_f(gv[1]) * av[1]); w.y = cvt_pk_bf16(silu_f(gv[2]) * av[2], silu_f(gv[3]) * av[3]);
        *(u32x2*)(act + (size_t)row * 2816 + ch) = w;
    }
}

__global__ void __launch_bounds__(NTHREADS) mega(Params p) {
    extern __shared__ __attribute__((aligned(16))) unsigned char smem[];
    LAS unsigned char* lds = (LAS unsigned char*)smem;
    cg::grid_group grid = cg::this_grid();

    for (int ph = p.ph_lo; ph < p.ph_hi; ++ph) {
        unsigned char* ws = (unsigned char*)p.in[opq(27)];
        float* const xout = (float*)p.in[opq(26)];
        float* mod = (float*)(ws + WS_MOD);
        float* xc = (float*)(ws + WS_XC);
        bf16_t* hbuf = (bf16_t*)(ws + WS_H);
        if (ph == 0) {
            prep_phase(p, lds);
#if defined(MK_DUP_OP) && MK_DUP_OP == 99
            grid.sync(); prep_phase(p, lds);
#endif
        } else {
            const int q = ph - 1, lp = q / 20; int r = q % 20; int layer, nmix;
            if (r < 9) { layer = 2 * lp; nmix = 5; } else { layer = 2 * lp + 1; r -= 9; nmix = 7; }
            const bool is_mla = layer & 1; const int j = layer >> 1;
            const float* modl = mod + (size_t)layer * 17 * 6144;
            const bool first = (layer == 0);
            int op = -1, gsel = 0, hf = 0;
            if (r < nmix) {
                if (!is_mla) { const int ops[5] = {0, 2, 3, 4, 2}; op = r == 0 ? 0 : r == 1 ? 2 : r == 2 ? 3 : r == 3 ? 4 : 2; (void)ops; gsel = r == 1 ? 0 : 1; }
                else { op = r == 0 ? 0 : r == 1 ? 2 : r == 2 ? 5 : r == 3 ? 2 : r == 4 ? 6 : r == 5 ? 7 : 2; gsel = r == 1 ? 2 : r == 3 ? 3 : 5; }
            } else {
                const int f = r - nmix;
                op = f == 0 ? 1 : f == 2 ? 8 : 2; gsel = f == 1 ? 6 : 7;
            }
#ifdef MK_DUP_OP
            for (int rep_ = 0; rep_ < ((op == MK_DUP_OP || (op == 2 && gsel == MK_DUP_OP - 100)) ? 2 : 1); ++rep_) {
            if (rep_) grid.sync();
#else
            {
#endif
            if (op == 0) {
                norm_phase(first ? p.in[opq(0)] : xout, first ? p.in[opq(2)] : xc, p.in[opq(6)] + layer * 1024, modl, 0, 1024, hbuf);
            } else if (op == 1) {
                norm_phase(xout, xc, p.in[opq(7)] + layer * 1024, modl, 3 * 1024, 4 * 1024, hbuf);
            } else if (op == 2) {
                const int ng = (gsel == 3) ? 2 : 1;
                for (int gi = 0; gi < ng; ++gi) {
                    pg8::Gemm g; Epi E; int kind = EPI_BF16;
                    E.ldc = 0; E.xch = (LAS float*)(lds + XCH_OFF); E.q0 = nullptr; E.q1 = nullptr; E.q2 = nullptr; E.q3 = nullptr; E.q4 = nullptr;
                    g.M = MR;
                    const int gs = gsel + gi;
                    if (gs == 0) { g.A = hbuf; g.Bt = (const bf16_t*)(ws + WS_GIN + j * SZ_GIN); g.N = 3328; g.K = 1024; g.lda = 1024; g.ldb = 1024;
                        kind = EPI_GLA_IN; E.q0 = ws + WS_QKVR; E.ldc = 3072; E.q1 = ws + WS_LR; }
                    else if (gs == 1 || gs == 5) { g.A = hbuf; g.Bt = (const bf16_t*)(ws + (gs == 1 ? WS_GOUT : WS_MOUT) + j * SZ_SQ); g.N = 1024; g.K = 1024; g.lda = 1024; g.ldb = 1024;
                        kind = EPI_RESID; E.q0 = (void*)(first ? p.in[opq(0)] : xout); E.q1 = (void*)(first ? p.in[opq(2)] : xc); E.q2 = xout; E.q3 = xc; E.q4 = (void*)(modl + 2 * 1024); }
                    else if (gs == 2) { g.A = hbuf; g.Bt = (const bf16_t*)(ws + WS_MDOWN + j * SZ_MDOWN); g.N = 768; g.K = 1024; g.lda = 1024; g.ldb = 1024;
                        E.q0 = ws + WS_DN; E.ldc = 768; }
                    else if (gs == 3) { g.A = (const bf16_t*)(ws + WS_CQN); g.Bt = (const bf16_t*)(ws + WS_MUQ + j * SZ_MUQ); g.N = 1536; g.K = 384; g.lda = 384; g.ldb = 384;
                        E.q0 = ws + WS_QRAW; E.ldc = 1536; }
                    else if (gs == 4) { g.A = (const bf16_t*)(ws + WS_CKVN); g.Bt = (const bf16_t*)(ws + WS_MUKV + j * SZ_MUKV); g.N = 2048; g.K = 256; g.lda = 256; g.ldb = 256;
                        kind = EPI_UKV; E.q0 = ws + WS_KB; E.q1 = ws + WS_VB; }
                    else if (gs == 6) { g.A = hbuf; g.Bt = (const bf16_t*)(ws + WS_FUP + (size_t)layer * SZ_FUP); g.N = 5632; g.K = 1024; g.lda = 1024; g.ldb = 1024;
                        kind = EPI_FFN_UP; E.q0 = ws + WS_ACT; E.ldc = 2816; E.q1 = (void*)(p.in[opq(23)] + (size_t)layer * 3 * 2 * DFF); E.q2 = (void*)(p.in[opq(24)] + (size_t)layer * 2 * DFF);
                        E.q3 = ws + WS_HALO; }
                    else { g.A = (const bf16_t*)(ws + WS_ACT); g.Bt = (const bf16_t*)(ws + WS_FDOWN + (size_t)layer * SZ_FDOWN); g.N = 1024; g.K = 2816; g.lda = 2816; g.ldb = 2816;
                        kind = EPI_RESID; E.q0 = xout; E.q1 = xc; E.q2 = xout; E.q3 = xc; E.q4 = (void*)(modl + 5 * 1024); }
                    pg8::StaticOrder S; S.init(g.M, g.N, (int)gridDim.x, (int)blockIdx.x);
                    if (kind == EPI_BF16) pg8::gemm_phase<Epi, EPI_BF16>(lds, g, S, E);
                    else if (kind == EPI_GLA_IN) pg8::gemm_phase<Epi, EPI_GLA_IN>(lds, g, S, E);
                    else if (kind == EPI_RESID) pg8::gemm_phase<Epi, EPI_RESID>(lds, g, S, E);
                    else if (kind == EPI_UKV) pg8::gemm_phase<Epi, EPI_UKV>(lds, g, S, E);
                    else pg8::gemm_phase<Epi, EPI_FFN_UP>(lds, g, S, E);
                    __syncthreads();
                }
            } else if (op == 3) {
                scan_phase((const bf16_t*)(ws + WS_QKVR), (const float*)(ws + WS_LR), p.in[opq(10)] + (size_t)j * 2 * 16 * 512, p.in[opq(11)] + (size_t)j * 2 * 512,
                           (bf16_t*)(ws + WS_OF), (bf16_t*)(ws + WS_OB), lds);
            } else if (op == 4) {
                glapost_phase((const bf16_t*)(ws + WS_OF), (const bf16_t*)(ws + WS_OB), (const bf16_t*)(ws + WS_QKVR), p.in[opq(12)] + j * 256, hbuf);
            } else if (op == 5) {
                mlamid_phase((const bf16_t*)(ws + WS_DN), p.in[opq(15)] + j * 384, p.in[opq(16)] + j * 256, p.in[opq(20)] + j * 192, (bf16_t*)(ws + WS_CQN), (bf16_t*)(ws + WS_CKVN), (bf16_t*)(ws + WS_KB));
            } else if (op == 6) {
                qkprep_phase((bf16_t*)(ws + WS_QRAW), (bf16_t*)(ws + WS_KB), p.in[opq(19)] + j * 192, p.in[opq(20)] + j * 192);
            } else if (op == 7) {
                attn_phase((const bf16_t*)(ws + WS_QRAW), (const bf16_t*)(ws + WS_KB), (const bf16_t*)(ws + WS_VB), hbuf, (char*)smem);
            } else if (op == 8) {
                fixup_phase((const float*)(ws + WS_HALO), p.in[opq(23)] + (size_t)layer * 3 * 2 * DFF, p.in[opq(24)] + (size_t)layer * 2 * DFF, (bf16_t*)(ws + WS_ACT));
            }
            }
        }
        if (ph + 1 < p.ph_hi) grid.sync();
    }
}

extern "C" void kernel_launch(void* const* d_in, const int* in_sizes, int n_in, void* d_out, int out_size, void* d_ws, size_t ws_size, hipStream_t stream) {
    static int grid = 0;
    if (grid == 0) {
        if (n_in != 26 || ws_size < WS_END) { fprintf(stderr, "kernel_launch: n_in %d ws %zu (need %zu)\n", n_in, ws_size, (size_t)WS_END); grid = -1; return; }
        int dev = 0, cus = 0, per_cu = 0;
        hipGetDevice(&dev);
        hipDeviceGetAttribute(&cus, hipDeviceAttributeMultiprocessorCount, dev);
        if (hipFuncSetAttribute((const void*)mega, hipFuncAttributeMaxDynamicSharedMemorySize, LDS_BYTES) != hipSuccess) { fprintf(stderr, "kernel_launch: hipFuncSetAttribute failed\n"); grid = -1; return; }
        if (hipOccupancyMaxActiveBlocksPerMultiprocessor(&per_cu, (const void*)mega, NTHREADS, LDS_BYTES) != hipSuccess || per_cu < 1) { fprintf(stderr, "kernel_launch: occupancy query %d\n", per_cu); per_cu = 1; }
        (void)hipGetLastError();
        grid = cus * per_cu;
        fprintf(stderr, "kernel_launch: grid %d (cus %d x %d)\n", grid, cus, per_cu);
    }
    if (grid < 0) return;
    Params p{};
    for (int i = 0; i < 26; ++i) p.in[i] = (const float*)d_in[i];
    p.in[26] = (const float*)d_out; p.in[27] = (const float*)d_ws;
#if MK_MULTI
    for (int ph = 0; ph < NPH; ++ph) {
        p.ph_lo = ph; p.ph_hi = ph + 1;
        hipLaunchKernelGGL(mega, dim3(grid), dim3(NTHREADS), LDS_BYTES, stream, p);
    }
#else
    p.ph_lo = 0; p.ph_hi = NPH;
    void* args[] = {&p};
    hipError_t e = hipLaunchCooperativeKernel((const void*)mega, dim3(grid), dim3(NTHREADS), args, LDS_BYTES, stream);
    if (e != hipSuccess) fprintf(stderr, "cooperative launch failed: %s (grid %d)\n", hipGetErrorString(e), grid);
#endif
}
```

Before: 15.27 ms.

## Fuse RMSNorm into residual GEMM epilogues and split GLA gate prep phase

The separate pre-norm phases are dropped. The residual epilogue now accumulates row sum-of-squares and writes the gain-and-scale-weighted activations in bf16. The consuming GEMM epilogues apply rstd and a precomputed shift-weight correction, using per-row stats and conv weights prefetched into LDS through global_load_lds. The GLA scan is split into a new gate-prep phase that precomputes gated chunk operands, and the QKV buffer layout is reorganised. This removes full read-and-write passes over the activations, at the cost of more workspace, more LDS, extra epilogue work and atomic-like reductions of the row stats.

```diff
diff --git a/kernel.hip b/kernel.hip
--- a/kernel.hip
+++ b/kernel.hip
@@ -24,9 +24,10 @@
 constexpr int KEYS = CTXL + SEQ;
 constexpr int DFF = 2816, DFFH = 1408;
 constexpr int NTHREADS = 512;
-constexpr int LDS_BYTES = 131072 + 12288;
+constexpr int LDS_BYTES = 131072 + 12288 + 2 * 5120 + 6144;
+constexpr int WIMG_F = 3072, PREW_F = 3072 + 2 * 1280;
 constexpr int XCH_OFF = 131072;
-constexpr int NPH = 41;
+constexpr int NPH = 43;
 
 constexpr size_t SZ_GIN = 3328ull * 1024 * 2, SZ_SQ = 1024ull * 1024 * 2, SZ_MDOWN = 768ull * 1024 * 2, SZ_MUQ = 1536ull * 384 * 2,
                  SZ_MUKV = 2048ull * 256 * 2, SZ_FUP = 5632ull * 1024 * 2, SZ_FDOWN = 1024ull * 2816 * 2;
@@ -40,14 +41,20 @@
 constexpr size_t WS_FDOWN = WS_FUP + 4 * SZ_FUP;
 constexpr size_t WS_MOD = WS_FDOWN + 4 * SZ_FDOWN;
 constexpr size_t SZ_MOD = 4ull * 17 * 6144 * 4;
-constexpr size_t WS_XC = WS_MOD + ((SZ_MOD + 255) / 256) * 256;
+constexpr size_t WS_RS = WS_MOD + ((SZ_MOD + 255) / 256) * 256;
+constexpr size_t WS_SHW = WS_RS + 2ull * MR * 4;
+constexpr size_t WS_XC = WS_SHW + 4ull * 2 * 17 * 5632 * 4;
 constexpr size_t WS_H = WS_XC + (size_t)TC * 1024 * 4;
 constexpr size_t WS_R = WS_H + (size_t)MR * 1024 * 2;
-constexpr size_t WS_QKVR = WS_R;
-constexpr size_t WS_LR = WS_QKVR + (size_t)MR * 3072 * 2;
-constexpr size_t WS_OF = WS_LR + (size_t)MR * 32 * 4;
-constexpr size_t WS_OB = WS_OF + (size_t)MR * 1024 * 2;
-constexpr size_t WS_GLA_END = WS_OB + (size_t)MR * 1024 * 2;
+constexpr size_t WS_QK = WS_R;
+constexpr size_t WS_VR = WS_QK + (size_t)MR * 1024 * 2;
+constexpr size_t WS_LR = WS_VR + (size_t)MR * 2048 * 2;
+constexpr int NCHI = NB * 2 * 4 * 68;
+constexpr size_t WS_GQ = WS_LR + (size_t)MR * 32 * 4;
+constexpr size_t WS_GK = WS_GQ + (size_t)NCHI * 64 * 128 * 2;
+constexpr size_t WS_GP = WS_GK + (size_t)NCHI * 64 * 128 * 2;
+constexpr size_t WS_GE = WS_GP + (size_t)NCHI * 64 * 64 * 2;
+constexpr size_t WS_GLA_END = WS_GE + (size_t)NCHI * 128 * 4;
 constexpr size_t WS_QRAW = WS_R;
 constexpr size_t WS_DN = WS_R;
 constexpr size_t WS_CQN = WS_QRAW + (size_t)MR * 1536 * 2;
@@ -57,7 +64,8 @@
 constexpr size_t WS_MLA_END = WS_VB + (size_t)NB * KEYS * 1024 * 2;
 constexpr size_t WS_ACT = WS_R;
 constexpr size_t WS_HALO = WS_ACT + (size_t)MR * 2816 * 2;
-constexpr size_t WS_FFN_END = WS_HALO + 272ull * 22 * 4 * 256 * 4;
+constexpr size_t WS_XSA = WS_HALO + 272ull * 22 * 4 * 256 * 4;
+constexpr size_t WS_FFN_END = WS_XSA + (size_t)MR * 1024 * 2;
 constexpr size_t WS_END = WS_GLA_END > WS_MLA_END ? (WS_GLA_END > WS_FFN_END ? WS_GLA_END : WS_FFN_END) : (WS_MLA_END > WS_FFN_END ? WS_MLA_END : WS_FFN_END);
 static_assert(WS_END <= (1ull << 30), "workspace over 1 GiB");
 
@@ -133,6 +141,7 @@
 #pragma unroll
                 for (int n = 0; n < 2; ++n) acc[a][b][m][n] = (f32x4){0.f, 0.f, 0.f, 0.f};
     bf16x8 At[4][2], B0[2][2], B1[2][2];
+    typename Epi::Pre pre;
     const char* cA = (const char*)g.A + (size_t)cur.pm * tstepA; const char* cB = (const char*)g.Bt + (size_t)cur.pn * tstepB;
     PG8_STAGE(PG8_SB(0, 0), cB, voffB); PG8_STAGE(PG8_SA(0, 0), cA, voffA); PG8_STAGE(PG8_SB(0, 1), cB + hstepB, voffB); PG8_STAGE(PG8_SA(0, 1), cA + hstepA, voffA);
     if (wr == 1) PG8_BAR;
@@ -142,6 +151,7 @@
     for (;;) {
         const bool has_next = S.next(ui + 1, nxt);
         const char* nA = has_next ? (const char*)g.A + (size_t)nxt.pm * tstepA : cA; const char* nB = has_next ? (const char*)g.Bt + (size_t)nxt.pn * tstepB : cB;
+        E.template prefetch<KIND>(pre, cur, wr, wc, fr, fq, ui & 1);
         for (int t = 0; t < nt; t += 2) {
             const bool last = (t == nt - 2);
             const char* a1 = cA + (size_t)(t + 1) * kstep;
@@ -164,7 +174,7 @@
             PG8_STAGE(PG8_SB(1, 1), b3 + hstepB, voffB);
             PG8_WAIT_V(6); PG8_BAR; PG8_MMA(1, 1, At, B1); PG8_BAR;
         }
-        E.template run<KIND>(acc, cur, wr, wc, fr, fq);
+        E.template run<KIND>(acc, pre, cur, wr, wc, fr, fq, ui & 1);
         if (!has_next) break;
 #pragma unroll
         for (int a = 0; a < 2; ++a)
@@ -196,8 +206,9 @@
 DI float dpp_ror1(float v) { return __int_as_float(__builtin_amdgcn_update_dpp(0, __float_as_int(v), 0x121, 0xf, 0xf, false)); }
 DI float dpp_ror15(float v) { return __int_as_float(__builtin_amdgcn_update_dpp(0, __float_as_int(v), 0x12F, 0xf, 0xf, false)); }
 struct Epi {
+    struct Pre { float rsv[2][4]; f32x4 sw[2][2]; f32x2 wl0, wl1; };
     int ldc; LAS float* xch;
-    void* q0; void* q1; void* q2; void* q3; void* q4;
+    void* q0; void* q1; void* q2; void* q3; void* q4; void* q5;
     static DI f32x4 ror1_4(f32x4 v) { float a, b, c, d;
         asm volatile("s_nop 1\n\tv_mov_b32_dpp %0, %4 row_ror:1 row_mask:0xf bank_mask:0xf\n\tv_mov_b32_dpp %1, %5 row_ror:1 row_mask:0xf bank_mask:0xf\n\tv_mov_b32_dpp %2, %6 row_ror:1 row_mask:0xf bank_mask:0xf\n\tv_mov_b32_dpp %3, %7 row_ror:1 row_mask:0xf bank_mask:0xf"
                      : "=&v"(a), "=&v"(b), "=&v"(c), "=&v"(d) : "v"(v[0]), "v"(v[1]), "v"(v[2]), "v"(v[3]));
@@ -212,20 +223,29 @@
         asm volatile("s_nop 1\n\tv_mov_b32_dpp %0, %4 row_ror:15 row_mask:0xf bank_mask:0xf\n\tv_mov_b32_dpp %1, %5 row_ror:15 row_mask:0xf bank_mask:0xf\n\tv_mov_b32_dpp %2, %6 row_ror:15 row_mask:0xf bank_mask:0xf\n\tv_mov_b32_dpp %3, %7 row_ror:15 row_mask:0xf bank_mask:0xf"
                      : "=&v"(a), "=&v"(b), "=&v"(c), "=&v"(d) : "v"(v[0]), "v"(v[1]), "v"(v[2]), "v"(v[3]));
         return (f32x4){a, b, c, d}; }
-    DI void ffn_up(const f32x4 (&acc)[2][2][4][2], const pg8::Unit& u, int wr, int wc, int fr, int fq) const {
-        bf16_t* O = (bf16_t*)q0; const float* cw = (const float*)q1; const float* cb = (const float*)q2; float* halo = (float*)q3;
+    DI void ffn_up(const f32x4 (&acc)[2][2][4][2], const pg8::Unit& u, int wr, int wc, int fr, int fq, int par) const {
+        bf16_t* O = (bf16_t*)q0; float* halo = (float*)q3;
         const int cl = wc * 32 + 8 * fq;
+        float rstd[2][4];
+        { const LAS float* pw = xch + PREW_F + (wr * 4 + wc) * 192;
+#pragma unroll
+          for (int g = 0; g < 8; ++g) rstd[g >> 2][g & 3] = rsqrtf(pw[g * 16 + fr] * (1.0f / 1024.0f) + 1e-6f); }
+        const LAS float* wbuf = xch + WIMG_F + par * 1280;
 #define XW(ST, TB, BJ, V0, V1) do { LAS float* xp_ = xch + ((((ST) + 1) * 2 + (TB)) * 2 + (BJ)) * 128 + cl; *(LAS f32x4*)xp_ = (V0); *(LAS f32x4*)(xp_ + 4) = (V1); } while (0)
-        if (fr == 0) { XW(wr, 0, 0, acc[0][0][0][0], acc[0][0][0][1]); XW(wr, 0, 1, acc[0][1][0][0], acc[0][1][0][1]); XW(2 + wr, 0, 0, acc[1][0][0][0], acc[1][0][0][1]); XW(2 + wr, 0, 1, acc[1][1][0][0], acc[1][1][0][1]); }
-        if (fr == 15) { XW(wr, 1, 0, acc[0][0][3][0], acc[0][0][3][1]); XW(wr, 1, 1, acc[0][1][3][0], acc[0][1][3][1]); XW(2 + wr, 1, 0, acc[1][0][3][0], acc[1][0][3][1]); XW(2 + wr, 1, 1, acc[1][1][3][0], acc[1][1][3][1]); }
+#define TR(AI, BJ, M, N) (acc[AI][BJ][M][N] * rstd[AI][M])
+        if (fr == 0) { XW(wr, 0, 0, TR(0, 0, 0, 0), TR(0, 0, 0, 1)); XW(wr, 0, 1, TR(0, 1, 0, 0), TR(0, 1, 0, 1)); XW(2 + wr, 0, 0, TR(1, 0, 0, 0), TR(1, 0, 0, 1)); XW(2 + wr, 0, 1, TR(1, 1, 0, 0), TR(1, 1, 0, 1)); }
+        if (fr == 15) { XW(wr, 1, 0, TR(0, 0, 3, 0), TR(0, 0, 3, 1)); XW(wr, 1, 1, TR(0, 1, 3, 0), TR(0, 1, 3, 1)); XW(2 + wr, 1, 0, TR(1, 0, 3, 0), TR(1, 0, 3, 1)); XW(2 + wr, 1, 1, TR(1, 1, 3, 0), TR(1, 1, 3, 1)); }
         { const f32x4 zz = (f32x4){0.f, 0.f, 0.f, 0.f}; if (fr == 0 && wr == 0) { XW(-1, 1, 0, zz, zz); XW(-1, 1, 1, zz, zz); } if (fr == 15 && wr == 1) { XW(4, 0, 0, zz, zz); XW(4, 0, 1, zz, zz); } }
 #undef XW
+        asm volatile("s_waitcnt lgkmcnt(0)" ::: "memory"); __builtin_amdgcn_s_barrier(); asm volatile("" ::: "memory"); __builtin_amdgcn_s_barrier(); asm volatile("" ::: "memory");
         {
             float* hp = halo + (size_t)(u.pm * 22 + u.pn) * 4 * 256 + cl;
-            if (wr == 0 && fr < 2) { float* h2 = hp + fr * 256; *(f32x4*)h2 = acc[0][0][0][0]; *(f32x4*)(h2 + 4) = acc[0][0][0][1]; *(f32x4*)(h2 + 128) = acc[0][1][0][0]; *(f32x4*)(h2 + 132) = acc[0][1][0][1]; }
-            if (wr == 1 && fr >= 14) { float* h2 = hp + (fr - 12) * 256; *(f32x4*)h2 = acc[1][0][3][0]; *(f32x4*)(h2 + 4) = acc[1][0][3][1]; *(f32x4*)(h2 + 128) = acc[1][1][3][0]; *(f32x4*)(h2 + 132) = acc[1][1][3][1]; }
-        }
-        asm volatile("s_waitcnt lgkmcnt(0)" ::: "memory"); __builtin_amdgcn_s_barrier(); asm volatile("" ::: "memory"); __builtin_amdgcn_s_barrier(); asm volatile("" ::: "memory");
+            const f32x4 sa0 = *(const LAS f32x4*)(wbuf + 512 + cl), sa1 = *(const LAS f32x4*)(wbuf + 512 + cl + 4), sg0 = *(const LAS f32x4*)(wbuf + 640 + 512 + cl), sg1 = *(const LAS f32x4*)(wbuf + 640 + 512 + cl + 4);
+            if (wr == 0 && fr < 2) { float* h2 = hp + fr * 256; *(f32x4*)h2 = TR(0, 0, 0, 0) + sa0; *(f32x4*)(h2 + 4) = TR(0, 0, 0, 1) + sa1; *(f32x4*)(h2 + 128) = TR(0, 1, 0, 0) + sg0; *(f32x4*)(h2 + 132) = TR(0, 1, 0, 1) + sg1; }
+            if (wr == 1 && fr >= 14) { float* h2 = hp + (fr - 12) * 256; *(f32x4*)h2 = TR(1, 0, 3, 0) + sa0; *(f32x4*)(h2 + 4) = TR(1, 0, 3, 1) + sa1; *(f32x4*)(h2 + 128) = TR(1, 1, 3, 0) + sg0; *(f32x4*)(h2 + 132) = TR(1, 1, 3, 1) + sg1; }
+        }
+#undef TR
+        asm volatile("" ::: "memory");
         const int rowt = u.pm * 256 + wr * 64 + fr;
         const bool f0 = fr == 0, f15 = fr == 15;
         f32x2 sg[2][4][4];
@@ -233,9 +253,10 @@
 #define H2(V, HH) __builtin_shufflevector(V, V, 2 * (HH), 2 * (HH) + 1)
 #define CONV_GROUP(BJ, Q, AI, OP) do { \
             const int st = 2 * (AI) + wr; \
-            const f32x2 pb = *(const LAS f32x2*)(xch + (((st) * 2 + 1) * 2 + (BJ)) * 128 + cl + 2 * (Q)); \
-            const f32x2 nb = *(const LAS f32x2*)(xch + (((st + 2) * 2 + 0) * 2 + (BJ)) * 128 + cl + 2 * (Q)); \
-            const f32x2 c0 = H2(acc[AI][BJ][0][(Q) >> 1], (Q) & 1), c1 = H2(acc[AI][BJ][1][(Q) >> 1], (Q) & 1), c2 = H2(acc[AI][BJ][2][(Q) >> 1], (Q) & 1), c3 = H2(acc[AI][BJ][3][(Q) >> 1], (Q) & 1); \
+            const f32x2 pb = *(const LAS f32x2*)(xch + (((st) * 2 + 1) * 2 + (BJ)) * 128 + cl + 2 * (Q)) + sw; \
+            const f32x2 nb = *(const LAS f32x2*)(xch + (((st + 2) * 2 + 0) * 2 + (BJ)) * 128 + cl + 2 * (Q)) + sw; \
+            const f32x2 c0 = H2(acc[AI][BJ][0][(Q) >> 1], (Q) & 1) * rstd[AI][0] + sw, c1 = H2(acc[AI][BJ][1][(Q) >> 1], (Q) & 1) * rstd[AI][1] + sw, \
+                        c2 = H2(acc[AI][BJ][2][(Q) >> 1], (Q) & 1) * rstd[AI][2] + sw, c3 = H2(acc[AI][BJ][3][(Q) >> 1], (Q) & 1) * rstd[AI][3] + sw; \
             const f32x2 R0 = ror1_2(c0), L0 = ror15_2(c0), L1 = ror15_2(c1); \
             { const f32x2 v = w0 * (f0 ? pb : R0) + w1 * c0 + w2 * (f15 ? L1 : L0) + bb; OP(sg[AI][0][Q], v); } \
             __builtin_amdgcn_sched_barrier(0); \
@@ -250,8 +271,8 @@
             __builtin_amdgcn_sched_barrier(0); } while (0)
 #define OP_G(dst, v) dst = SILU2(v)
 #define OP_A(dst, v) dst *= v
-#define CONV_W(BJ, Q) const int ch = (BJ) * 2816 + u.pn * 128 + cl + 2 * (Q); \
-            const f32x2 w0 = *(const f32x2*)(cw + ch), w1 = *(const f32x2*)(cw + 5632 + ch), w2 = *(const f32x2*)(cw + 2 * 5632 + ch), bb = *(const f32x2*)(cb + ch);
+#define CONV_W(BJ, Q) const LAS float* wp_ = wbuf + (BJ) * 640 + cl + 2 * (Q); \
+            const f32x2 w0 = *(const LAS f32x2*)wp_, w1 = *(const LAS f32x2*)(wp_ + 128), w2 = *(const LAS f32x2*)(wp_ + 256), bb = *(const LAS f32x2*)(wp_ + 384), sw = *(const LAS f32x2*)(wp_ + 512);
         { CONV_W(1, 0) CONV_GROUP(1, 0, 0, OP_G); CONV_GROUP(1, 0, 1, OP_G); }
         { CONV_W(1, 1) CONV_GROUP(1, 1, 0, OP_G); CONV_GROUP(1, 1, 1, OP_G); }
         { CONV_W(1, 2) CONV_GROUP(1, 2, 0, OP_G); CONV_GROUP(1, 2, 1, OP_G); }
@@ -272,38 +293,97 @@
 #undef ST16
     }
     template <int K> static constexpr bool perm_of() { return K != EPI_RESID; }
-    template <int kind> DI void run(const f32x4 (&acc)[2][2][4][2], const pg8::Unit& u, int wr, int wc, int fr, int fq) const {
+    template <int kind> DI void prefetch(Pre& P, const pg8::Unit& u, int wr, int wc, int fr, int fq, int par) const {
+        (void)P;
+        if constexpr (kind == EPI_GLA_IN || kind == EPI_BF16 || kind == EPI_FFN_UP) {
+            const float* rsb = (const float*)(kind == EPI_FFN_UP ? q4 : q3);
+            if (rsb) {
+                LAS float* pw = xch + PREW_F + (wr * 4 + wc) * 192;
+                const int bidx = u.pm < 256 ? (u.pm >> 4) : 16;
+                if (fq == 0) {
+                    const float* rsp = rsb + u.pm * 256 + wr * 64 + fr;
+#pragma unroll
+                    for (int g = 0; g < 8; ++g) __builtin_amdgcn_global_load_lds((const unsigned*)(rsp + (g >> 2) * 128 + (g & 3) * 16), (LAS unsigned*)(pw + g * 16), 4, 0, 0);
+                    if constexpr (kind != EPI_FFN_UP) {
+                        const float* sw = (const float*)q4 + (size_t)bidx * 5632 + u.pn * 256 + (fr >> 3) * 128 + wc * 32 + (fr & 7) * 4;
+                        __builtin_amdgcn_global_load_lds((const unsigned*)sw, (LAS unsigned*)(pw + 128), 16, 0, 0);
+                    }
+                }
+                if constexpr (kind == EPI_FFN_UP) {
+                    const int wid = wr * 4 + wc;
+                    if (wid < 5) {
+                        const float* cw = (const float*)q1; const float* cb = (const float*)q2; const float* shw = (const float*)q5 + (size_t)bidx * 5632 + u.pn * 256;
+                        const int i4 = (wid * 64 + fq * 16 + fr) * 4, bjw = i4 / 640, rem = i4 % 640, kw = rem >> 7, c_ = rem & 127;
+                        const float* srcw = kw < 3 ? cw + kw * 5632 + bjw * 2816 + u.pn * 128 + c_ : kw == 3 ? cb + bjw * 2816 + u.pn * 128 + c_ : shw + bjw * 128 + c_;
+                        __builtin_amdgcn_global_load_lds((const unsigned*)srcw, (LAS unsigned*)(xch + WIMG_F + par * 1280 + wid * 256), 16, 0, 0);
+                    }
+                }
+            }
+        }
+    }
+    template <int kind> DI void run(const f32x4 (&acc)[2][2][4][2], const Pre& P, const pg8::Unit& u, int wr, int wc, int fr, int fq, int par) const {
         asm volatile("" : "+v"(fr), "+v"(fq));
-        if constexpr (kind == EPI_FFN_UP) { ffn_up(acc, u, wr, wc, fr, fq); return; }
+        if constexpr (kind == EPI_FFN_UP) { ffn_up(acc, u, wr, wc, fr, fq, par); return; }
         if constexpr (kind == EPI_RESID) {
-            const float* base_l = (const float*)q0; const float* base_c = (const float*)q1; float* out_l = (float*)q2; float* out_c = (float*)q3; const float* gate = (const float*)q4;
+            const float* base_l = (const float*)q0; const float* base_c = (const float*)q1; float* out_l = (float*)q2; unsigned char* wsb = (unsigned char*)q3; float* out_c = (float*)(wsb + WS_XC);
+            const float* modl = (const float*)q4; const float* gnext = (const float*)q5;
             const int bidx = u.pm < 256 ? (u.pm >> 4) : 16;
-            const float* gv = gate + (size_t)bidx * 6144;
+            const float* gv = modl + (size_t)bidx * 6144 + (ldc ? 5 * 1024 : 2 * 1024);
             const float* bp = u.pm < 256 ? base_l + (size_t)u.pm * 256 * 1024 : base_c + (size_t)(u.pm - 256) * 256 * 1024;
             float* op = u.pm < 256 ? out_l + (size_t)u.pm * 256 * 1024 : out_c + (size_t)(u.pm - 256) * 256 * 1024;
             const int col0 = u.pn * 256 + wc * 32 + 4 * fq;
-            f32x4 gt[2][2];
+            f32x4 gt[2][2], gn[2][2];
 #pragma unroll
             for (int bj = 0; bj < 2; ++bj)
 #pragma unroll
                 for (int n = 0; n < 2; ++n) gt[bj][n] = *(const f32x4*)(gv + col0 + bj * 128 + n * 16);
+            if (gnext) {
+                const float* scn = ldc ? modl + (size_t)(17 + bidx) * 6144 + 1024 : modl + (size_t)bidx * 6144 + 4 * 1024;
+#pragma unroll
+                for (int bj = 0; bj < 2; ++bj)
+#pragma unroll
+                    for (int n = 0; n < 2; ++n) gn[bj][n] = *(const f32x4*)(gnext + col0 + bj * 128 + n * 16) * (*(const f32x4*)(scn + col0 + bj * 128 + n * 16) + 1.0f);
+            }
+            bf16_t* xs = (bf16_t*)(wsb + (ldc ? WS_H : WS_XSA)) + (size_t)u.pm * 256 * 1024;
+            float* rs = (float*)(wsb + WS_RS) + (ldc ? MR : 0) + u.pm * 256;
 #pragma unroll
             for (int ai = 0; ai < 2; ++ai)
 #pragma unroll
                 for (int m = 0; m < 4; ++m) {
-                    const size_t off = (size_t)(ai * 128 + wr * 64 + m * 16 + fr) * 1024 + col0;
+                    const int rl = ai * 128 + wr * 64 + m * 16 + fr;
+                    const size_t off = (size_t)rl * 1024 + col0;
+                    float ssq = 0.f;
 #pragma unroll
                     for (int bj = 0; bj < 2; ++bj)
 #pragma unroll
                         for (int n = 0; n < 2; ++n) {
                             const f32x4 bs = *(const f32x4*)(bp + off + bj * 128 + n * 16);
-                            *(f32x4*)(op + off + bj * 128 + n * 16) = bs + gt[bj][n] * acc[ai][bj][m][n];
+                            const f32x4 xn = bs + gt[bj][n] * acc[ai][bj][m][n];
+                            *(f32x4*)(op + off + bj * 128 + n * 16) = xn;
+                            if (gnext) {
+                                ssq += xn[0] * xn[0] + xn[1] * xn[1] + xn[2] * xn[2] + xn[3] * xn[3];
+                                const f32x4 y = xn * gn[bj][n];
+                                u32x2 w; w.x = cvt_pk_bf16(y[0], y[1]); w.y = cvt_pk_bf16(y[2], y[3]);
+                                *(u32x2*)(xs + off + bj * 128 + n * 16) = w;
+                            }
                         }
+                    if (gnext) {
+                        ssq += __shfl_xor(ssq, 16); ssq += __shfl_xor(ssq, 32);
+                        if (fq == 0) unsafeAtomicAdd(rs + rl, ssq);
+                    }
                 }
             return;
         } else {
         bf16_t* O = (bf16_t*)q0; float* lr = (float*)q1; bf16_t* KB = (bf16_t*)q0; bf16_t* VB = (bf16_t*)q1;
         const int rowt = u.pm * 256 + wr * 64 + fr;
+        f32x4 swv[2][2]; float rsv[2][4];
+        if constexpr (kind == EPI_GLA_IN || kind == EPI_BF16) {
+            if (q3) { const LAS float* pw = xch + PREW_F + (wr * 4 + wc) * 192;
+#pragma unroll
+                for (int g = 0; g < 8; ++g) rsv[g >> 2][g & 3] = pw[g * 16 + fr];
+#pragma unroll
+                for (int bj = 0; bj < 2; ++bj) { swv[bj][0] = *(const LAS f32x4*)(pw + 128 + bj * 32 + 8 * fq); swv[bj][1] = *(const LAS f32x4*)(pw + 128 + bj * 32 + 8 * fq + 4); } }
+        }
 #pragma unroll
         for (int ai = 0; ai < 2; ++ai)
 #pragma unroll
@@ -313,6 +393,12 @@
                 for (int bj = 0; bj < 2; ++bj) {
                     f32x4 v0 = acc[ai][bj][m][0], v1 = acc[ai][bj][m][1];
                     const int cin = bj * 128 + wc * 32 + 8 * fq;
+                    if constexpr (kind == EPI_GLA_IN || kind == EPI_BF16) {
+                        if (q3) {
+                            const float rstd = rsqrtf(rsv[ai][m] * (1.0f / 1024.0f) + 1e-6f);
+                            v0 = v0 * rstd + swv[bj][0]; v1 = v1 * rstd + swv[bj][1];
+                        }
+                    }
                     if constexpr (kind == EPI_GLA_IN) {
                         if (u.pn == 12) {
                             if (bj == 0 && wc == 0) { float* lp = lr + (size_t)row * 32 + 8 * fq; *(f32x4*)lp = v0; *(f32x4*)(lp + 4) = v1; }
@@ -321,7 +407,10 @@
                         if (u.pn < 2) { v0 *= 0.08838834764831845f; v1 *= 0.08838834764831845f; }
                     }
                     u32x4 w; w.x = cvt_pk_bf16(v0[0], v0[1]); w.y = cvt_pk_bf16(v0[2], v0[3]); w.z = cvt_pk_bf16(v1[0], v1[1]); w.w = cvt_pk_bf16(v1[2], v1[3]);
-                    if constexpr (kind == EPI_UKV) {
+                    if constexpr (kind == EPI_GLA_IN) {
+                        if (u.pn < 4) *(u32x4*)(O + (size_t)row * 1024 + u.pn * 256 + cin) = w;
+                        else *(u32x4*)((bf16_t*)q2 + (size_t)row * 2048 + (u.pn - 4) * 256 + cin) = w;
+                    } else if constexpr (kind == EPI_UKV) {
                         int key;
                         if (u.pm < 256) { const int b = u.pm >> 4; key = b * KEYS + CTXL + (row - b * SEQ); }
                         else { const int b = u.pm - 256; key = b * KEYS + (row - TL - b * CTXL); }
@@ -382,6 +471,7 @@
     }
     for (int idx = gtid; idx < 2 * 114688; idx += gstride) { const int j = idx / 114688, o = idx % 114688; ((unsigned*)(ws + WS_GIN + j * SZ_GIN + 3104ull * 1024 * 2))[o] = 0u; }
     for (int idx = gtid; idx < 2 * 32768; idx += gstride) { const int j = idx / 32768, o = idx % 32768; ((unsigned*)(ws + WS_MDOWN + j * SZ_MDOWN + 704ull * 1024 * 2))[o] = 0u; }
+    for (int idx = gtid; idx < MR; idx += gstride) ((float*)(ws + WS_RS))[idx] = 0.f;
     LAS float* sl = (LAS float*)lds;
     LAS float* red = (LAS float*)(lds + 81920);
     __syncthreads();
@@ -413,180 +503,264 @@
     }
 }
 
+DI void shw_phase(unsigned char* ws, LAS unsigned char* lds) {
+    const int tid = tid_opq(), wave = tid >> 6, lane = tid & 63;
+    LAS float* sl = (LAS float*)lds;
+    const float* mod = (const float*)(ws + WS_MOD);
+    constexpr int NCH = 4 * 44 + 6 + 26 + 6;
+    for (int ch = blockIdx.x; ch < NCH; ch += gridDim.x) {
+        int layer, kind, n0; const bf16_t* Bt;
+        if (ch < 176) { layer = ch / 44; kind = 1; n0 = (ch % 44) * 128; Bt = (const bf16_t*)(ws + WS_FUP + (size_t)layer * SZ_FUP); }
+        else if (ch < 182) { layer = 1; kind = 0; n0 = (ch - 176) * 128; Bt = (const bf16_t*)(ws + WS_MDOWN); }
+        else if (ch < 208) { layer = 2; kind = 0; n0 = (ch - 182) * 128; Bt = (const bf16_t*)(ws + WS_GIN + SZ_GIN); }
+        else { layer = 3; kind = 0; n0 = (ch - 208) * 128; Bt = (const bf16_t*)(ws + WS_MDOWN + SZ_MDOWN); }
+        __syncthreads();
+        for (int idx = tid; idx < 17 * 256; idx += NTHREADS) { const int b = idx >> 8, k4 = (idx & 255) * 4;
+            *(LAS f32x4*)(sl + b * 1024 + k4) = *(const f32x4*)(mod + (size_t)(layer * 17 + b) * 6144 + (kind ? 3 * 1024 : 0) + k4); }
+        __syncthreads();
+        float* out = (float*)(ws + WS_SHW) + (size_t)((layer * 2 + kind) * 17) * 5632;
+#pragma unroll 1
+        for (int i = 0; i < 16; ++i) {
+            const int n = n0 + wave * 16 + i;
+            float w[16];
+#pragma unroll
+            for (int j = 0; j < 4; ++j) { const u32x2 t = *(const u32x2*)(Bt + (size_t)n * 1024 + j * 256 + lane * 4); w[4 * j] = bf_lo(t.x); w[4 * j + 1] = bf_hi(t.x); w[4 * j + 2] = bf_lo(t.y); w[4 * j + 3] = bf_hi(t.y); }
+            float mine = 0.f;
+#pragma unroll 1
+            for (int b = 0; b < 17; ++b) {
+                float a = 0.f;
+#pragma unroll
+                for (int j = 0; j < 4; ++j) { const f32x4 sv = *(const LAS f32x4*)(sl + b * 1024 + j * 256 + lane * 4); a += sv[0] * w[4 * j] + sv[1] * w[4 * j + 1] + sv[2] * w[4 * j + 2] + sv[3] * w[4 * j + 3]; }
+                a = wave_sum(a);
+                if (lane == b) mine = a;
+            }
+            if (lane < 17) out[(size_t)lane * 5632 + n] = mine;
+        }
+    }
+    __syncthreads();
+}
+
 DI void norm_phase(const float* xl, const float* xc, const float* gain, const float* modl, int sh_off, int sc_off, bf16_t* h) {
     const int tid = tid_opq(), wave = tid >> 6, lane = tid & 63;
-    for (int row = blockIdx.x * 8 + wave; row < MR; row += gridDim.x * 8) {
-        const float* src = row < TL ? xl + (size_t)row * 1024 : xc + (size_t)(row - TL) * 1024;
-        const float* mb = modl + (size_t)(row < TL ? (row >> 12) : 16) * 6144;
-        f32x4 v[4]; float ss = 0.f;
-#pragma unroll
-        for (int i = 0; i < 4; ++i) { v[i] = *(const f32x4*)(src + i * 256 + lane * 4); ss += v[i][0] * v[i][0] + v[i][1] * v[i][1] + v[i][2] * v[i][2] + v[i][3] * v[i][3]; }
-        ss = wave_sum(ss);
-        const float rstd = rsqrtf(ss * (1.0f / 1024.0f) + 1e-6f);
+    for (int row0 = (blockIdx.x * 8 + wave) * 4; row0 < MR; row0 += gridDim.x * 32) {
+        const float* src = row0 < TL ? xl + (size_t)row0 * 1024 : xc + (size_t)(row0 - TL) * 1024;
+        const float* mb = modl + (size_t)(row0 < TL ? (row0 >> 12) : 16) * 6144;
+        f32x4 v[4][4]; float ss[4];
+#pragma unroll
+        for (int r = 0; r < 4; ++r)
+#pragma unroll
+            for (int i = 0; i < 4; ++i) v[r][i] = *(const f32x4*)(src + (size_t)r * 1024 + i * 256 + lane * 4);
+#pragma unroll
+        for (int r = 0; r < 4; ++r) { float t = 0.f;
+#pragma unroll
+            for (int i = 0; i < 4; ++i) t += v[r][i][0] * v[r][i][0] + v[r][i][1] * v[r][i][1] + v[r][i][2] * v[r][i][2] + v[r][i][3] * v[r][i][3];
+            ss[r] = t; }
+#pragma unroll
+        for (int o = 32; o >= 1; o >>= 1) {
+#pragma unroll
+            for (int r = 0; r < 4; ++r) ss[r] += __shfl_xor(ss[r], o);
+        }
 #pragma unroll
         for (int i = 0; i < 4; ++i) {
             const int c = i * 256 + lane * 4;
             const f32x4 g = *(const f32x4*)(gain + c), sc = *(const f32x4*)(mb + sc_off + c), sh = *(const f32x4*)(mb + sh_off + c);
-            const f32x4 y = (v[i] * rstd * g) * (sc + 1.0f) + sh;
-            u32x2 w; w.x = cvt_pk_bf16(y[0], y[1]); w.y = cvt_pk_bf16(y[2], y[3]);
-            *(u32x2*)(h + (size_t)row * 1024 + c) = w;
-        }
-    }
-}
-
-DI void scan_phase(const bf16_t* qkvr, const float* lr, const float* w2, const float* gb, bf16_t* of, bf16_t* ob, LAS unsigned char* lds) {
-    constexpr int QD = 0, KI = 17408, KST = 34816, VT = 53248, ST = 71680, PP = 106496, LRS = 115712, SEG = 123904, BL = 128000;
+            const f32x4 gs = g * (sc + 1.0f);
+#pragma unroll
+            for (int r = 0; r < 4; ++r) {
+                const float rstd = rsqrtf(ss[r] * (1.0f / 1024.0f) + 1e-6f);
+                const f32x4 y = (v[r][i] * rstd) * gs + sh;
+                u32x2 w; w.x = cvt_pk_bf16(y[0], y[1]); w.y = cvt_pk_bf16(y[2], y[3]);
+                *(u32x2*)(h + (size_t)(row0 + r) * 1024 + c) = w;
+            }
+        }
+    }
+}
+
+DI void scan_rowbase(int dir, int b, int c, int& rb, int& sg) {
+    if (dir == 0) { sg = 1; rb = c < 4 ? TL + b * CTXL + c * 64 : b * SEQ + (c - 4) * 64; }
+    else { sg = -1; rb = c < 4 ? TL + b * CTXL + 255 - c * 64 : b * SEQ + 4095 - (c - 4) * 64; }
+}
+struct GPStage { unsigned qv[8], kv[8]; f32x4 lrv; float w2r[16][2]; f32x2 gbias; };
+DI void gp_load(GPStage& S, int item, const bf16_t* qk, const float* lr, const float* w2, const float* gb, int tid, int wave, int d0) {
+    const int c = item % 68, rest = item / 68, h = rest & 3, dir = (rest >> 2) & 1, b = rest >> 3;
+    int rowbase, sgn; scan_rowbase(dir, b, c, rowbase, sgn);
+#pragma unroll
+    for (int i = 0; i < 8; ++i) { const size_t ro = (size_t)(rowbase + sgn * (wave * 8 + i)) * 1024; S.qv[i] = *(const unsigned*)(qk + ro + h * 128 + d0); S.kv[i] = *(const unsigned*)(qk + ro + 512 + h * 128 + d0); }
+    S.lrv = (f32x4){0.f, 0.f, 0.f, 0.f};
+    if (tid < 256) S.lrv = *(const f32x4*)(lr + (size_t)(rowbase + sgn * (tid >> 2)) * 32 + dir * 16 + (tid & 3) * 4);
+#pragma unroll
+    for (int r = 0; r < 16; ++r) { const f32x2 t = *(const f32x2*)(w2 + (size_t)(dir * 16 + r) * 512 + h * 128 + d0); S.w2r[r][0] = t.x; S.w2r[r][1] = t.y; }
+    S.gbias = *(const f32x2*)(gb + dir * 512 + h * 128 + d0);
+}
+DI void gp_item(const GPStage& S, int item, bf16_t* GQ, bf16_t* GK, bf16_t* GP, float* GE, LAS unsigned char* lds, int tid, int wave, int lane) {
+    constexpr int QD = 0, KI = 17408, LRS = 34816, SEG = 38912;
+    const int l15 = lane & 15, lq = lane >> 4, d0 = 2 * lane;
+    if (tid < 256) *(LAS f32x4*)(lds + LRS + (tid >> 2) * 64 + (tid & 3) * 16) = S.lrv;
+    __syncthreads();
+    const LAS float* lrs = (const LAS float*)(lds + LRS);
+    float bl0[8], bl1[8]; float cum0 = 0.f, cum1 = 0.f;
+#pragma unroll
+    for (int i = 0; i < 8; ++i) {
+        const int s = wave * 8 + i;
+        float z0 = S.gbias.x, z1 = S.gbias.y;
+#pragma unroll
+        for (int r4 = 0; r4 < 4; ++r4) { const f32x4 lv = *(const LAS f32x4*)(lrs + s * 16 + r4 * 4);
+#pragma unroll
+            for (int j = 0; j < 4; ++j) { z0 += lv[j] * S.w2r[r4 * 4 + j][0]; z1 += lv[j] * S.w2r[r4 * 4 + j][1]; } }
+        const float g0 = (fminf(z0, 0.f) - __logf(1.0f + __expf(-fabsf(z0)))) * 0.0625f;
+        const float g1 = (fminf(z1, 0.f) - __logf(1.0f + __expf(-fabsf(z1)))) * 0.0625f;
+        cum0 += g0; cum1 += g1; bl0[i] = cum0; bl1[i] = cum1;
+    }
+    *(LAS f32x2*)(lds + SEG + (wave * 128 + d0) * 4) = (f32x2){cum0, cum1};
+    __syncthreads();
+    float off0 = 0.f, off1 = 0.f, tot0 = 0.f, tot1 = 0.f;
+#pragma unroll
+    for (int w = 0; w < 8; ++w) { const f32x2 t = *(const LAS f32x2*)(lds + SEG + (w * 128 + d0) * 4); tot0 += t.x; tot1 += t.y; if (w < wave) { off0 += t.x; off1 += t.y; } }
+    if (wave == 0) *(f32x2*)(GE + (size_t)item * 128 + d0) = (f32x2){__expf(tot0), __expf(tot1)};
+    {
+        unsigned ks0[4], ks1[4];
+        bf16_t* gq = GQ + (size_t)item * 8192;
+#pragma unroll
+        for (int i = 0; i < 8; ++i) {
+            const int s = wave * 8 + i;
+            const float b0 = off0 + bl0[i], b1 = off1 + bl1[i];
+            const float q0 = bf_lo(S.qv[i]), q1 = bf_hi(S.qv[i]), k0 = bf_lo(S.kv[i]), k1 = bf_hi(S.kv[i]);
+            const unsigned qd = cvt_pk_bf16(q0 * __expf(b0), q1 * __expf(b1));
+            *(LAS unsigned*)(lds + QD + s * 272 + d0 * 2) = qd;
+            *(unsigned*)(gq + s * 128 + d0) = qd;
+            *(LAS unsigned*)(lds + KI + s * 272 + d0 * 2) = cvt_pk_bf16(k0 * __expf(-b0), k1 * __expf(-b1));
+            const float e0 = k0 * __expf(tot0 - b0), e1 = k1 * __expf(tot1 - b1);
+            if (i & 1) { ks0[i >> 1] = (ks0[i >> 1] & 0xffffu) | (cvt_pk_bf16(0.f, e0) & 0xffff0000u); ks1[i >> 1] = (ks1[i >> 1] & 0xffffu) | (cvt_pk_bf16(0.f, e1) & 0xffff0000u); }
+            else { ks0[i >> 1] = cvt_pk_bf16(e0, 0.f) & 0xffffu; ks1[i >> 1] = cvt_pk_bf16(e1, 0.f) & 0xffffu; }
+        }
+        bf16_t* gk = GK + (size_t)item * 8192;
+        *(u32x4*)(gk + d0 * 64 + wave * 8) = (u32x4){ks0[0], ks0[1], ks0[2], ks0[3]};
+        *(u32x4*)(gk + (d0 + 1) * 64 + wave * 8) = (u32x4){ks1[0], ks1[1], ks1[2], ks1[3]};
+    }
+    __syncthreads();
+    {
+        bf16_t* gp = GP + (size_t)item * 4096;
+        const int t0 = 16 * (wave >> 1);
+#pragma unroll
+        for (int j = 0; j < 2; ++j) {
+            const int s0 = 16 * ((wave & 1) * 2 + j);
+            f32x4 a4 = (f32x4){0.f, 0.f, 0.f, 0.f};
+#pragma unroll
+            for (int kk = 0; kk < 4; ++kk) {
+                const bf16x8 af = *(const LAS bf16x8*)(lds + QD + (t0 + l15) * 272 + (kk * 32 + 8 * lq) * 2);
+                const bf16x8 bf = *(const LAS bf16x8*)(lds + KI + (s0 + l15) * 272 + (kk * 32 + 8 * lq) * 2);
+                a4 = __builtin_amdgcn_mfma_f32_16x16x32_bf16(af, bf, a4, 0, 0, 0);
+            }
+            const int sc = s0 + l15;
+#pragma unroll
+            for (int r = 0; r < 4; ++r) { const int t = t0 + 4 * lq + r; gp[t * 64 + sc] = f2bf(sc <= t ? a4[r] : 0.f); }
+        }
+    }
+}
+DI void gateprep_phase(const bf16_t* qk, const float* lr, const float* w2, const float* gb, bf16_t* GQ, bf16_t* GK, bf16_t* GP, float* GE, LAS unsigned char* lds) {
+    const int tid = tid_opq(), wave = __builtin_amdgcn_readfirstlane(tid >> 6), lane = tid & 63, d0 = 2 * lane;
+    const int G = gridDim.x;
+    GPStage A, B;
+    int item = opq((int)blockIdx.x);
+    if (item < NCHI) gp_load(A, item, qk, lr, w2, gb, tid, wave, d0);
+    for (; item < NCHI; item += 2 * G) {
+        if (item + G < NCHI) gp_load(B, item + G, qk, lr, w2, gb, tid, wave, d0);
+        gp_item(A, item, GQ, GK, GP, GE, lds, tid, wave, lane);
+        if (item + G < NCHI) {
+            if (item + 2 * G < NCHI) gp_load(A, item + 2 * G, qk, lr, w2, gb, tid, wave, d0);
+            gp_item(B, item + G, GQ, GK, GP, GE, lds, tid, wave, lane);
+        }
+    }
+    __syncthreads();
+}
+
+DI void scan_phase(const bf16_t* vr, const bf16_t* GQ, const bf16_t* GK, const bf16_t* GP, const float* GE, bf16_t* of, bf16_t* ob, LAS unsigned char* lds) {
+    constexpr int QD = 0, KST = 17408, VT = 35840, ST = 54272, PP = 89088, BL = 98304;
     const int tid = tid_opq(), wave = __builtin_amdgcn_readfirstlane(tid >> 6), lane = tid & 63;
-    const int l31 = lane & 31, lh = lane >> 5, l15 = lane & 15, lq = lane >> 4;
+    const int l31 = lane & 31, lh = lane >> 5;
     for (int item = blockIdx.x; item < 256; item += gridDim.x) {
         const int b = item >> 4, dir = (item >> 3) & 1, h = (item >> 1) & 3, dvh = item & 1;
         bf16_t* obuf = dir ? ob : of;
         const int d0 = 2 * lane;
-        float w2r[16][2];
-#pragma unroll
-        for (int r = 0; r < 16; ++r) { const f32x2 t = *(const f32x2*)(w2 + (size_t)(dir * 16 + r) * 512 + h * 128 + d0); w2r[r][0] = t.x; w2r[r][1] = t.y; }
-        const f32x2 gbias = *(const f32x2*)(gb + dir * 512 + h * 128 + d0);
+        const int gi0 = ((b * 2 + dir) * 4 + h) * 68;
         f32x16 Sacc[2];
 #pragma unroll
         for (int i = 0; i < 16; ++i) { Sacc[0][i] = 0.f; Sacc[1][i] = 0.f; }
         __syncthreads();
         for (int o = tid; o < 34816 / 16; o += NTHREADS) *(LAS u32x4*)(lds + ST + o * 16) = (u32x4){0u, 0u, 0u, 0u};
-        unsigned qv[8], kv[8], vv[8]; f32x4 lrv = (f32x4){0.f, 0.f, 0.f, 0.f};
-        const int qcol = h * 128 + d0, kcol = 512 + h * 128 + d0, vcol = 1024 + h * 256 + dvh * 128 + d0;
-#define SCAN_ROWBASE(c, rb, sg) do { if (dir == 0) { sg = 1; rb = (c) < 4 ? TL + b * CTXL + (c) * 64 : b * SEQ + ((c) - 4) * 64; } \
-                                     else { sg = -1; rb = (c) < 4 ? TL + b * CTXL + 255 - (c) * 64 : b * SEQ + 4095 - ((c) - 4) * 64; } } while (0)
-#define SCAN_LOAD(c) do { int rb_, sg_; SCAN_ROWBASE(c, rb_, sg_); \
-        _Pragma("unroll") for (int i = 0; i < 8; ++i) { const size_t ro = (size_t)(rb_ + sg_ * (wave * 8 + i)) * 3072; \
-            qv[i] = *(const unsigned*)(qkvr + ro + qcol); kv[i] = *(const unsigned*)(qkvr + ro + kcol); vv[i] = *(const unsigned*)(qkvr + ro + vcol); } \
-        if (tid < 256) lrv = *(const f32x4*)(lr + (size_t)(rb_ + sg_ * (tid >> 2)) * 32 + dir * 16 + (tid & 3) * 4); } while (0)
-        SCAN_LOAD(0);
-        if (tid < 256) *(LAS f32x4*)(lds + LRS + (tid >> 2) * 64 + (tid & 3) * 16) = lrv;
-        __syncthreads();
-        for (int c = 0; c < 68; ++c) {
-            int rowbase, sgn; SCAN_ROWBASE(c, rowbase, sgn);
-            const LAS float* lrs = (const LAS float*)(lds + LRS + (c & 1) * 4096);
-            float bl0[8], bl1[8]; float cum0 = 0.f, cum1 = 0.f;
-#pragma unroll
-            for (int i = 0; i < 8; ++i) {
-                const int s = wave * 8 + i;
-                float z0 = gbias.x, z1 = gbias.y;
-#pragma unroll
-                for (int r4 = 0; r4 < 4; ++r4) { const f32x4 lv = *(const LAS f32x4*)(lrs + s * 16 + r4 * 4);
-#pragma unroll
-                    for (int j = 0; j < 4; ++j) { z0 += lv[j] * w2r[r4 * 4 + j][0]; z1 += lv[j] * w2r[r4 * 4 + j][1]; } }
-                const float g0 = (fminf(z0, 0.f) - __logf(1.0f + __expf(-fabsf(z0)))) * 0.0625f;
-                const float g1 = (fminf(z1, 0.f) - __logf(1.0f + __expf(-fabsf(z1)))) * 0.0625f;
-                cum0 += g0; cum1 += g1; bl0[i] = cum0; bl1[i] = cum1;
-            }
-            *(LAS f32x2*)(lds + SEG + (wave * 128 + d0) * 4) = (f32x2){cum0, cum1};
-            __syncthreads();
-            float off0 = 0.f, off1 = 0.f, tot0 = 0.f, tot1 = 0.f;
-#pragma unroll
-            for (int w = 0; w < 8; ++w) { const f32x2 t = *(const LAS f32x2*)(lds + SEG + (w * 128 + d0) * 4); tot0 += t.x; tot1 += t.y; if (w < wave) { off0 += t.x; off1 += t.y; } }
-            if (wave == 0) *(LAS f32x2*)(lds + BL + d0 * 4) = (f32x2){tot0, tot1};
-            {
-                unsigned ks0[4], ks1[4], vt0[4], vt1[4];
-#pragma unroll
-                for (int i = 0; i < 8; ++i) {
-                    const int s = wave * 8 + i;
-                    const float b0 = off0 + bl0[i], b1 = off1 + bl1[i];
-                    const float q0 = bf_lo(qv[i]), q1 = bf_hi(qv[i]), k0 = bf_lo(kv[i]), k1 = bf_hi(kv[i]);
-                    *(LAS unsigned*)(lds + QD + s * 272 + d0 * 2) = cvt_pk_bf16(q0 * __expf(b0), q1 * __expf(b1));
-                    *(LAS unsigned*)(lds + KI + s * 272 + d0 * 2) = cvt_pk_bf16(k0 * __expf(-b0), k1 * __expf(-b1));
-                    const float e0 = k0 * __expf(tot0 - b0), e1 = k1 * __expf(tot1 - b1);
-                    if (i & 1) { ks0[i >> 1] = (ks0[i >> 1] & 0xffffu) | (cvt_pk_bf16(0.f, e0) & 0xffff0000u); ks1[i >> 1] = (ks1[i >> 1] & 0xffffu) | (cvt_pk_bf16(0.f, e1) & 0xffff0000u);
-                                 vt0[i >> 1] = (vt0[i >> 1] & 0xffffu) | (vv[i] << 16); vt1[i >> 1] = (vt1[i >> 1] & 0xffffu) | (vv[i] & 0xffff0000u); }
-                    else { ks0[i >> 1] = cvt_pk_bf16(e0, 0.f) & 0xffffu; ks1[i >> 1] = cvt_pk_bf16(e1, 0.f) & 0xffffu; vt0[i >> 1] = vv[i] & 0xffffu; vt1[i >> 1] = vv[i] >> 16; }
-                }
-                *(LAS u32x4*)(lds + KST + d0 * 144 + wave * 16) = (u32x4){ks0[0], ks0[1], ks0[2], ks0[3]};
-                *(LAS u32x4*)(lds + KST + (d0 + 1) * 144 + wave * 16) = (u32x4){ks1[0], ks1[1], ks1[2], ks1[3]};
-                *(LAS u32x4*)(lds + VT + d0 * 144 + wave * 16) = (u32x4){vt0[0], vt0[1], vt0[2], vt0[3]};
-                *(LAS u32x4*)(lds + VT + (d0 + 1) * 144 + wave * 16) = (u32x4){vt1[0], vt1[1], vt1[2], vt1[3]};
-            }
-            __syncthreads();
-            if (c + 1 < 68) SCAN_LOAD(c + 1);
-            {
-                const int t0 = 16 * (wave >> 1);
-#pragma unroll
-                for (int j = 0; j < 2; ++j) {
-                    const int s0 = 16 * ((wave & 1) * 2 + j);
-                    f32x4 a4 = (f32x4){0.f, 0.f, 0.f, 0.f};
-#pragma unroll
-                    for (int kk = 0; kk < 4; ++kk) {
-                        const bf16x8 af = *(const LAS bf16x8*)(lds + QD + (t0 + l15) * 272 + (kk * 32 + 8 * lq) * 2);
-                        const bf16x8 bf = *(const LAS bf16x8*)(lds + KI + (s0 + l15) * 272 + (kk * 32 + 8 * lq) * 2);
-                        a4 = __builtin_amdgcn_mfma_f32_16x16x32_bf16(af, bf, a4, 0, 0, 0);
-                    }
-                    const int s = s0 + l15;
-#pragma unroll
-                    for (int r = 0; r < 4; ++r) { const int t = t0 + 4 * lq + r; *(LAS bf16_t*)(lds + PP + t * 144 + s * 2) = f2bf(s <= t ? a4[r] : 0.f); }
-                }
-            }
-            __syncthreads();
-            {
-                const int tq = wave >> 2, vq = wave & 3;
-                f32x16 oacc;
-#pragma unroll
-                for (int i = 0; i < 16; ++i) oacc[i] = 0.f;
-#pragma unroll
-                for (int kk = 0; kk < 8; ++kk) {
-                    const bf16x8 af = *(const LAS bf16x8*)(lds + QD + (32 * tq + l31) * 272 + (kk * 16 + 8 * lh) * 2);
-                    const bf16x8 bf = *(const LAS bf16x8*)(lds + ST + (32 * vq + l31) * 272 + (kk * 16 + 8 * lh) * 2);
-                    oacc = __builtin_amdgcn_mfma_f32_32x32x16_bf16(af, bf, oacc, 0, 0, 0);
-                }
-#pragma unroll
-                for (int kk = 0; kk < 4; ++kk) {
-                    const bf16x8 af = *(const LAS bf16x8*)(lds + PP + (32 * tq + l31) * 144 + (kk * 16 + 8 * lh) * 2);
-                    const bf16x8 bf = *(const LAS bf16x8*)(lds + VT + (32 * vq + l31) * 144 + (kk * 16 + 8 * lh) * 2);
-                    oacc = __builtin_amdgcn_mfma_f32_32x32x16_bf16(af, bf, oacc, 0, 0, 0);
-                }
-                const int ocol = h * 256 + dvh * 128 + 32 * vq + l31;
-#pragma unroll
-                for (int r = 0; r < 16; ++r) { const int t = 32 * tq + crow(r, lh); obuf[(size_t)(rowbase + sgn * t) * 1024 + ocol] = f2bf(oacc[r]); }
-            }
-            {
-                const int vq = wave & 3;
-#pragma unroll
-                for (int j = 0; j < 2; ++j) {
-                    const int dq = 2 * (wave >> 2) + j;
-#pragma unroll
-                    for (int r = 0; r < 16; ++r) Sacc[j][r] *= __expf(*(const LAS float*)(lds + BL + (32 * dq + crow(r, lh)) * 4));
-#pragma unroll
-                    for (int kk = 0; kk < 4; ++kk) {
-                        const bf16x8 af = *(const LAS bf16x8*)(lds + KST + (32 * dq + l31) * 144 + (kk * 16 + 8 * lh) * 2);
-                        const bf16x8 bf = *(const LAS bf16x8*)(lds + VT + (32 * vq + l31) * 144 + (kk * 16 + 8 * lh) * 2);
-                        Sacc[j] = __builtin_amdgcn_mfma_f32_32x32x16_bf16(af, bf, Sacc[j], 0, 0, 0);
-                    }
-                }
-            }
-            if (tid < 256) *(LAS f32x4*)(lds + LRS + ((c + 1) & 1) * 4096 + (tid >> 2) * 64 + (tid & 3) * 16) = lrv;
-            __syncthreads();
-            {
-                const int vq = wave & 3;
-#pragma unroll
-                for (int j = 0; j < 2; ++j) {
-                    const int dq = 2 * (wave >> 2) + j;
-#pragma unroll
-                    for (int g = 0; g < 4; ++g) {
-                        u32x2 w; w.x = cvt_pk_bf16(Sacc[j][4 * g], Sacc[j][4 * g + 1]); w.y = cvt_pk_bf16(Sacc[j][4 * g + 2], Sacc[j][4 * g + 3]);
-                        *(LAS u32x2*)(lds + ST + (32 * vq + l31) * 272 + (32 * dq + 8 * g + 4 * lh) * 2) = w;
-                    }
-                }
-            }
-        }
+        const int vcol = h * 256 + dvh * 128 + d0;
+        struct ScStage { u32x4 gq0, gq1, gk0, gk1, gp0; unsigned vv[8]; float ebv; } A, B;
+        A.ebv = 0.f; B.ebv = 0.f;
+#define SCAN_LOAD(S, c) do { int rb_, sg_; scan_rowbase(dir, b, (c), rb_, sg_); const size_t gi_ = (size_t)(gi0 + (c)); \
+        S.gq0 = *(const u32x4*)(GQ + gi_ * 8192 + tid * 8); S.gq1 = *(const u32x4*)(GQ + gi_ * 8192 + 4096 + tid * 8); \
+        S.gk0 = *(const u32x4*)(GK + gi_ * 8192 + tid * 8); S.gk1 = *(const u32x4*)(GK + gi_ * 8192 + 4096 + tid * 8); \
+        S.gp0 = *(const u32x4*)(GP + gi_ * 4096 + tid * 8); if (tid < 128) S.ebv = GE[gi_ * 128 + tid]; \
+        _Pragma("unroll") for (int i = 0; i < 8; ++i) S.vv[i] = *(const unsigned*)(vr + (size_t)(rb_ + sg_ * (wave * 8 + i)) * 2048 + vcol); } while (0)
+#define SCAN_CHUNK(S, c) do { \
+            int rowbase, sgn; scan_rowbase(dir, b, (c), rowbase, sgn); \
+            { const int e0 = tid * 8, e1 = 4096 + tid * 8; \
+              *(LAS u32x4*)(lds + QD + (e0 >> 7) * 272 + (e0 & 127) * 2) = S.gq0; *(LAS u32x4*)(lds + QD + (e1 >> 7) * 272 + (e1 & 127) * 2) = S.gq1; \
+              *(LAS u32x4*)(lds + KST + (e0 >> 6) * 144 + (e0 & 63) * 2) = S.gk0; *(LAS u32x4*)(lds + KST + (e1 >> 6) * 144 + (e1 & 63) * 2) = S.gk1; \
+              *(LAS u32x4*)(lds + PP + (e0 >> 6) * 144 + (e0 & 63) * 2) = S.gp0; \
+              if (tid < 128) *(LAS float*)(lds + BL + tid * 4) = S.ebv; \
+              unsigned vt0[4], vt1[4]; \
+              _Pragma("unroll") for (int i = 0; i < 8; ++i) { \
+                  if (i & 1) { vt0[i >> 1] = (vt0[i >> 1] & 0xffffu) | (S.vv[i] << 16); vt1[i >> 1] = (vt1[i >> 1] & 0xffffu) | (S.vv[i] & 0xffff0000u); } \
+                  else { vt0[i >> 1] = S.vv[i] & 0xffffu; vt1[i >> 1] = S.vv[i] >> 16; } } \
+              *(LAS u32x4*)(lds + VT + d0 * 144 + wave * 16) = (u32x4){vt0[0], vt0[1], vt0[2], vt0[3]}; \
+              *(LAS u32x4*)(lds + VT + (d0 + 1) * 144 + wave * 16) = (u32x4){vt1[0], vt1[1], vt1[2], vt1[3]}; \
+            } \
+            __syncthreads();     \
+            if ((c) + 2 < 68) SCAN_LOAD(S, (c) + 2); \
+            { \
+                const int tq = wave >> 2, vq = wave & 3; \
+                f32x16 oacc; \
+                _Pragma("unroll") for (int i = 0; i < 16; ++i) oacc[i] = 0.f; \
+                _Pragma("unroll") for (int kk = 0; kk < 8; ++kk) { \
+                    const bf16x8 af = *(const LAS bf16x8*)(lds + QD + (32 * tq + l31) * 272 + (kk * 16 + 8 * lh) * 2); \
+                    const bf16x8 bf = *(const LAS bf16x8*)(lds + ST + (32 * vq + l31) * 272 + (kk * 16 + 8 * lh) * 2); \
+                    oacc = __builtin_amdgcn_mfma_f32_32x32x16_bf16(af, bf, oacc, 0, 0, 0); } \
+                _Pragma("unroll") for (int kk = 0; kk < 4; ++kk) { \
+                    const bf16x8 af = *(const LAS bf16x8*)(lds + PP + (32 * tq + l31) * 144 + (kk * 16 + 8 * lh) * 2); \
+                    const bf16x8 bf = *(const LAS bf16x8*)(lds + VT + (32 * vq + l31) * 144 + (kk * 16 + 8 * lh) * 2); \
+                    oacc = __builtin_amdgcn_mfma_f32_32x32x16_bf16(af, bf, oacc, 0, 0, 0); } \
+                const int ocol = h * 256 + dvh * 128 + 32 * vq + l31; \
+                _Pragma("unroll") for (int r = 0; r < 16; ++r) { const int t = 32 * tq + crow(r, lh); obuf[(size_t)(rowbase + sgn * t) * 1024 + ocol] = f2bf(oacc[r]); } \
+            } \
+            { \
+                const int vq = wave & 3; \
+                _Pragma("unroll") for (int j = 0; j < 2; ++j) { \
+                    const int dq = 2 * (wave >> 2) + j; \
+                    _Pragma("unroll") for (int r = 0; r < 16; ++r) Sacc[j][r] *= *(const LAS float*)(lds + BL + (32 * dq + crow(r, lh)) * 4); \
+                    _Pragma("unroll") for (int kk = 0; kk < 4; ++kk) { \
+                        const bf16x8 af = *(const LAS bf16x8*)(lds + KST + (32 * dq + l31) * 144 + (kk * 16 + 8 * lh) * 2); \
+                        const bf16x8 bf = *(const LAS bf16x8*)(lds + VT + (32 * vq + l31) * 144 + (kk * 16 + 8 * lh) * 2); \
+                        Sacc[j] = __builtin_amdgcn_mfma_f32_32x32x16_bf16(af, bf, Sacc[j], 0, 0, 0); } } \
+            } \
+            __syncthreads();     \
+            { \
+                const int vq = wave & 3; \
+                _Pragma("unroll") for (int j = 0; j < 2; ++j) { \
+                    const int dq = 2 * (wave >> 2) + j; \
+                    _Pragma("unroll") for (int g = 0; g < 4; ++g) { \
+                        u32x2 w; w.x = cvt_pk_bf16(Sacc[j][4 * g], Sacc[j][4 * g + 1]); w.y = cvt_pk_bf16(Sacc[j][4 * g + 2], Sacc[j][4 * g + 3]); \
+                        *(LAS u32x2*)(lds + ST + (32 * vq + l31) * 272 + (32 * dq + 8 * g + 4 * lh) * 2) = w; } } \
+            } } while (0)
+        SCAN_LOAD(A, 0); SCAN_LOAD(B, 1);
+        for (int c = 0; c < 68; c += 2) { SCAN_CHUNK(A, c); SCAN_CHUNK(B, c + 1); }
+#undef SCAN_CHUNK
 #undef SCAN_LOAD
-#undef SCAN_ROWBASE
     }
     __syncthreads();
 }
 
-DI void glapost_phase(const bf16_t* of, const bf16_t* ob, const bf16_t* qkvr, const float* onorm, bf16_t* a) {
+DI void glapost_phase(const bf16_t* of, const bf16_t* ob, const bf16_t* vr, const float* onorm, bf16_t* a) {
     const int tid = tid_opq(), wave = tid >> 6, lane = tid & 63;
     const int c0 = lane * 16;
     for (int row = blockIdx.x * 8 + wave; row < MR; row += gridDim.x * 8) {
         const u32x4 f0 = *(const u32x4*)(of + (size_t)row * 1024 + c0), f1 = *(const u32x4*)(of + (size_t)row * 1024 + c0 + 8);
         const u32x4 b0 = *(const u32x4*)(ob + (size_t)row * 1024 + c0), b1 = *(const u32x4*)(ob + (size_t)row * 1024 + c0 + 8);
-        const u32x4 r0 = *(const u32x4*)(qkvr + (size_t)row * 3072 + 2048 + c0), r1 = *(const u32x4*)(qkvr + (size_t)row * 3072 + 2048 + c0 + 8);
+        const u32x4 r0 = *(const u32x4*)(vr + (size_t)row * 2048 + 1024 + c0), r1 = *(const u32x4*)(vr + (size_t)row * 2048 + 1024 + c0 + 8);
         float o[16], rr[16];
 #pragma unroll
         for (int j = 0; j < 4; ++j) {
@@ -864,19 +1038,20 @@
             grid.sync(); prep_phase(p, lds);
 #endif
         } else {
-            const int q = ph - 1, lp = q / 20; int r = q % 20; int layer, nmix;
-            if (r < 9) { layer = 2 * lp; nmix = 5; } else { layer = 2 * lp + 1; r -= 9; nmix = 7; }
+            const int q = ph - 1, lp = q / 21; int r = q % 21; int layer, nmix;
+            if (r < 10) { layer = 2 * lp; nmix = 6; } else { layer = 2 * lp + 1; r -= 10; nmix = 7; }
             const bool is_mla = layer & 1; const int j = layer >> 1;
             const float* modl = mod + (size_t)layer * 17 * 6144;
             const bool first = (layer == 0);
             int op = -1, gsel = 0, hf = 0;
             if (r < nmix) {
-                if (!is_mla) { const int ops[5] = {0, 2, 3, 4, 2}; op = r == 0 ? 0 : r == 1 ? 2 : r == 2 ? 3 : r == 3 ? 4 : 2; (void)ops; gsel = r == 1 ? 0 : 1; }
+                if (!is_mla) { op = r == 0 ? 0 : r == 1 ? 2 : r == 2 ? 9 : r == 3 ? 3 : r == 4 ? 4 : 2; gsel = r == 1 ? 0 : 1; }
                 else { op = r == 0 ? 0 : r == 1 ? 2 : r == 2 ? 5 : r == 3 ? 2 : r == 4 ? 6 : r == 5 ? 7 : 2; gsel = r == 1 ? 2 : r == 3 ? 3 : 5; }
             } else {
                 const int f = r - nmix;
                 op = f == 0 ? 1 : f == 2 ? 8 : 2; gsel = f == 1 ? 6 : 7;
             }
+            if (op == 1 || (op == 0 && layer > 0)) continue;
 #ifdef MK_DUP_OP
             for (int rep_ = 0; rep_ < ((op == MK_DUP_OP || (op == 2 && gsel == MK_DUP_OP - 100)) ? 2 : 1); ++rep_) {
             if (rep_) grid.sync();
@@ -884,31 +1059,34 @@
             {
 #endif
             if (op == 0) {
-                norm_phase(first ? p.in[opq(0)] : xout, first ? p.in[opq(2)] : xc, p.in[opq(6)] + layer * 1024, modl, 0, 1024, hbuf);
-            } else if (op == 1) {
-                norm_phase(xout, xc, p.in[opq(7)] + layer * 1024, modl, 3 * 1024, 4 * 1024, hbuf);
+                norm_phase(p.in[opq(0)], p.in[opq(2)], p.in[opq(6)], modl, 0, 1024, hbuf);
+                shw_phase(ws, lds);
             } else if (op == 2) {
                 const int ng = (gsel == 3) ? 2 : 1;
                 for (int gi = 0; gi < ng; ++gi) {
                     pg8::Gemm g; Epi E; int kind = EPI_BF16;
-                    E.ldc = 0; E.xch = (LAS float*)(lds + XCH_OFF); E.q0 = nullptr; E.q1 = nullptr; E.q2 = nullptr; E.q3 = nullptr; E.q4 = nullptr;
+                    E.ldc = 0; E.xch = (LAS float*)(lds + XCH_OFF); E.q0 = nullptr; E.q1 = nullptr; E.q2 = nullptr; E.q3 = nullptr; E.q4 = nullptr; E.q5 = nullptr;
+                    float* const shw_mix = (float*)(ws + WS_SHW) + (size_t)(layer * 2) * 17 * 5632; float* const shw_ffn = shw_mix + 17 * 5632;
+                    float* const rs0 = (float*)(ws + WS_RS); float* const rs1 = rs0 + MR;
                     g.M = MR;
                     const int gs = gsel + gi;
                     if (gs == 0) { g.A = hbuf; g.Bt = (const bf16_t*)(ws + WS_GIN + j * SZ_GIN); g.N = 3328; g.K = 1024; g.lda = 1024; g.ldb = 1024;
-                        kind = EPI_GLA_IN; E.q0 = ws + WS_QKVR; E.ldc = 3072; E.q1 = ws + WS_LR; }
+                        kind = EPI_GLA_IN; E.q0 = ws + WS_QK; E.ldc = 1024; E.q1 = ws + WS_LR; E.q2 = ws + WS_VR; if (!first) { E.q3 = rs1; E.q4 = shw_mix; } }
                     else if (gs == 1 || gs == 5) { g.A = hbuf; g.Bt = (const bf16_t*)(ws + (gs == 1 ? WS_GOUT : WS_MOUT) + j * SZ_SQ); g.N = 1024; g.K = 1024; g.lda = 1024; g.ldb = 1024;
-                        kind = EPI_RESID; E.q0 = (void*)(first ? p.in[opq(0)] : xout); E.q1 = (void*)(first ? p.in[opq(2)] : xc); E.q2 = xout; E.q3 = xc; E.q4 = (void*)(modl + 2 * 1024); }
+                        kind = EPI_RESID; E.ldc = 0; E.q0 = (void*)(first ? p.in[opq(0)] : xout); E.q1 = (void*)(first ? p.in[opq(2)] : xc); E.q2 = xout; E.q3 = ws; E.q4 = (void*)modl; E.q5 = (void*)(p.in[opq(7)] + layer * 1024);
+                        for (int i = blockIdx.x * NTHREADS + tid_opq(); i < MR; i += gridDim.x * NTHREADS) rs1[i] = 0.f; }
                     else if (gs == 2) { g.A = hbuf; g.Bt = (const bf16_t*)(ws + WS_MDOWN + j * SZ_MDOWN); g.N = 768; g.K = 1024; g.lda = 1024; g.ldb = 1024;
-                        E.q0 = ws + WS_DN; E.ldc = 768; }
+                        E.q0 = ws + WS_DN; E.ldc = 768; E.q3 = rs1; E.q4 = shw_mix; }
                     else if (gs == 3) { g.A = (const bf16_t*)(ws + WS_CQN); g.Bt = (const bf16_t*)(ws + WS_MUQ + j * SZ_MUQ); g.N = 1536; g.K = 384; g.lda = 384; g.ldb = 384;
                         E.q0 = ws + WS_QRAW; E.ldc = 1536; }
                     else if (gs == 4) { g.A = (const bf16_t*)(ws + WS_CKVN); g.Bt = (const bf16_t*)(ws + WS_MUKV + j * SZ_MUKV); g.N = 2048; g.K = 256; g.lda = 256; g.ldb = 256;
                         kind = EPI_UKV; E.q0 = ws + WS_KB; E.q1 = ws + WS_VB; }
-                    else if (gs == 6) { g.A = hbuf; g.Bt = (const bf16_t*)(ws + WS_FUP + (size_t)layer * SZ_FUP); g.N = 5632; g.K = 1024; g.lda = 1024; g.ldb = 1024;
+                    else if (gs == 6) { g.A = (const bf16_t*)(ws + WS_XSA); g.Bt = (const bf16_t*)(ws + WS_FUP + (size_t)layer * SZ_FUP); g.N = 5632; g.K = 1024; g.lda = 1024; g.ldb = 1024;
                         kind = EPI_FFN_UP; E.q0 = ws + WS_ACT; E.ldc = 2816; E.q1 = (void*)(p.in[opq(23)] + (size_t)layer * 3 * 2 * DFF); E.q2 = (void*)(p.in[opq(24)] + (size_t)layer * 2 * DFF);
-                        E.q3 = ws + WS_HALO; }
+                        E.q3 = ws + WS_HALO; E.q4 = rs0; E.q5 = shw_ffn; }
                     else { g.A = (const bf16_t*)(ws + WS_ACT); g.Bt = (const bf16_t*)(ws + WS_FDOWN + (size_t)layer * SZ_FDOWN); g.N = 1024; g.K = 2816; g.lda = 2816; g.ldb = 2816;
-                        kind = EPI_RESID; E.q0 = xout; E.q1 = xc; E.q2 = xout; E.q3 = xc; E.q4 = (void*)(modl + 5 * 1024); }
+                        kind = EPI_RESID; E.ldc = 1; E.q0 = xout; E.q1 = xc; E.q2 = xout; E.q3 = ws; E.q4 = (void*)modl; E.q5 = layer < 3 ? (void*)(p.in[opq(6)] + (layer + 1) * 1024) : nullptr;
+                        for (int i = blockIdx.x * NTHREADS + tid_opq(); i < MR; i += gridDim.x * NTHREADS) rs0[i] = 0.f; }
                     pg8::StaticOrder S; S.init(g.M, g.N, (int)gridDim.x, (int)blockIdx.x);
                     if (kind == EPI_BF16) pg8::gemm_phase<Epi, EPI_BF16>(lds, g, S, E);
                     else if (kind == EPI_GLA_IN) pg8::gemm_phase<Epi, EPI_GLA_IN>(lds, g, S, E);
@@ -918,10 +1096,13 @@
                     __syncthreads();
                 }
             } else if (op == 3) {
-                scan_phase((const bf16_t*)(ws + WS_QKVR), (const float*)(ws + WS_LR), p.in[opq(10)] + (size_t)j * 2 * 16 * 512, p.in[opq(11)] + (size_t)j * 2 * 512,
-                           (bf16_t*)(ws + WS_OF), (bf16_t*)(ws + WS_OB), lds);
+                scan_phase((const bf16_t*)(ws + WS_VR), (const bf16_t*)(ws + WS_GQ), (const bf16_t*)(ws + WS_GK), (const bf16_t*)(ws + WS_GP), (const float*)(ws + WS_GE),
+                           hbuf, (bf16_t*)(ws + WS_QK), lds);
+            } else if (op == 9) {
+                gateprep_phase((const bf16_t*)(ws + WS_QK), (const float*)(ws + WS_LR), p.in[opq(10)] + (size_t)j * 2 * 16 * 512, p.in[opq(11)] + (size_t)j * 2 * 512,
+                               (bf16_t*)(ws + WS_GQ), (bf16_t*)(ws + WS_GK), (bf16_t*)(ws + WS_GP), (float*)(ws + WS_GE), lds);
             } else if (op == 4) {
-                glapost_phase((const bf16_t*)(ws + WS_OF), (const bf16_t*)(ws + WS_OB), (const bf16_t*)(ws + WS_QKVR), p.in[opq(12)] + j * 256, hbuf);
+                glapost_phase(hbuf, (const bf16_t*)(ws + WS_QK), (const bf16_t*)(ws + WS_VR), p.in[opq(12)] + j * 256, hbuf);
             } else if (op == 5) {
                 mlamid_phase((const bf16_t*)(ws + WS_DN), p.in[opq(15)] + j * 384, p.in[opq(16)] + j * 256, p.in[opq(20)] + j * 192, (bf16_t*)(ws + WS_CQN), (bf16_t*)(ws + WS_CKVN), (bf16_t*)(ws + WS_KB));
             } else if (op == 6) {
```

Result: faster. 14.91 ms (-2.4%).
